# Optimization experiments

Hardware: AMD Instinct MI355X
Metric: run time of the kernel (lower is better)

The kernel has to match this reference:

```python
"""Two-layer hybrid diffusion backbone over latent tokens with a context prefix.

Layer 0 (even): RMSNorm + adaLN, one combined input projection split into
  (A) 2-D neighbourhood attention over the 64-wide latent grid (window
      min(8,ROWS) x 16, clamped at borders, learned per-head relative-position
      bias) whose latent queries also attend to all context keys in one softmax;
  (B) FNet mixing: real part of the 2-D DFT over (positions, group channels)
      for 8 channel groups, followed by a per-group linear map;
  concatenated into one output projection, gated residual.
Layer 1 (odd): RMSNorm + adaLN, short gated convolution y = W_out(B * conv3(C * v)).
Every layer: RMSNorm + adaLN + PEER product-key expert retrieval, gated residual.
Final RMSNorm.

Inputs: x (BATCH, SEQ, D_MODEL), c (BATCH, D_MODEL), ctx (BATCH, CTX_LEN, D_MODEL),
        c_ctx (D_MODEL,), plus weights. Output: (BATCH, SEQ, D_MODEL).
"""
import jax, jax.numpy as jnp
from jax import lax
import numpy as np

D_MODEL = 1024
BATCH = 16
SEQ = 2048
DEPTH = 2

GRID_W = 64
CTX_LEN = 256
HEAD_DIM = 64
NA_HEADS = 8
NA_WIDTH = NA_HEADS * HEAD_DIM
KH_MAX = 8
KW = 16
FN_GROUPS = 8
FN_GROUP_DIM = 64
FN_WIDTH = FN_GROUPS * FN_GROUP_DIM
AB_IN = 3 * NA_WIDTH + FN_WIDTH
AB_OUT = NA_WIDTH + FN_WIDTH
CONV_K = 3
PEER_HEADS = 8
PEER_NKEYS = 128
PEER_EXPERTS = PEER_NKEYS * PEER_NKEYS
PEER_DK = 256
PEER_DK_HALF = PEER_DK // 2
PEER_TOPK = 16
PEER_BLOCK = 128
EPS = 1e-6


def rmsnorm(x, g):
    x32 = x.astype(jnp.float32)
    y = x32 * lax.rsqrt(jnp.mean(x32 * x32, axis=-1, keepdims=True) + EPS)
    return y.astype(x.dtype) * g


def adaln_chunks(cvec, w, b):
    m = jax.nn.silu(cvec) @ w + b
    return jnp.split(m.reshape(-1, 1, m.shape[-1]), 6, axis=-1)


def modulate(x, shift, scale):
    return x * (1 + scale) + shift


def split_heads(t):
    b, n, _ = t.shape
    return t.reshape(b, n, NA_HEADS, HEAD_DIM)


def neighbourhood_attention(q, k, v, k_ctx, v_ctx, rpb):
    b, s, h, dh = q.shape
    rows = s // GRID_W
    kh = min(KH_MAX, rows)
    qg = (q * dh ** -0.5).reshape(b, rows, GRID_W, h, dh)
    kg = k.reshape(b, rows, GRID_W, h, dh)
    vg = v.reshape(b, rows, GRID_W, h, dh)
    cols = np.arange(GRID_W)
    col_start = np.clip(cols - KW // 2, 0, GRID_W - KW)
    in_win = (cols[None, :] >= col_start[:, None]) & (cols[None, :] < col_start[:, None] + KW)
    col_off = np.clip(cols[None, :] - cols[:, None] + KW - 1, 0, 2 * KW - 2)
    rpb32 = rpb.astype(jnp.float32)
    n_win = kh * GRID_W

    def row_step(r):
        start = jnp.clip(r - kh // 2, 0, rows - kh)
        q_r = lax.dynamic_index_in_dim(qg, r, axis=1, keepdims=False)
        k_b = lax.dynamic_slice_in_dim(kg, start, kh, axis=1)
        v_b = lax.dynamic_slice_in_dim(vg, start, kh, axis=1)
        row_off = start + jnp.arange(kh) - r + KH_MAX - 1
        bias = rpb32[:, row_off[:, None, None], col_off[None]]
        bias = jnp.where(in_win[None, None], bias, -jnp.inf).transpose(0, 2, 1, 3)
        s_win = jnp.einsum('bqhd,brkhd->bhqrk', q_r, k_b).astype(jnp.float32) + bias
        s_ctx = jnp.einsum('bqhd,blhd->bhql', q_r, k_ctx).astype(jnp.float32)
        logits = jnp.concatenate([s_win.reshape(b, h, GRID_W, n_win), s_ctx], axis=-1)
        p = jax.nn.softmax(logits, axis=-1).astype(v.dtype)
        p_win = p[..., :n_win].reshape(b, h, GRID_W, kh, GRID_W)
        p_ctx = p[..., n_win:]
        return (jnp.einsum('bhqrk,brkhd->bqhd', p_win, v_b)
                + jnp.einsum('bhql,blhd->bqhd', p_ctx, v_ctx))

    out = lax.map(row_step, jnp.arange(rows))
    return out.transpose(1, 0, 2, 3, 4).reshape(b, s, h * dh)


def context_attention(q, k, v):
    b, n, h, dh = q.shape
    s = jnp.einsum('bqhd,bkhd->bhqk', q * dh ** -0.5, k).astype(jnp.float32)
    p = jax.nn.softmax(s, axis=-1).astype(v.dtype)
    return jnp.einsum('bhqk,bkhd->bqhd', p, v).reshape(b, n, h * dh)


def fourier_mix(f, w):
    b, n, _ = f.shape
    fg = f.reshape(b, n, FN_GROUPS, FN_GROUP_DIM).astype(jnp.float32)
    spec = jnp.fft.fft2(fg, axes=(1, 3), norm="ortho").real.astype(f.dtype)
    return jnp.einsum('bngc,gce->bnge', spec, w).reshape(b, n, FN_WIDTH)


def ab_mixer(h, h_ctx, w_in, w_out, rpb, fn_w, ctx_out):
    q, k, v, f = jnp.split(h @ w_in, [NA_WIDTH, 2 * NA_WIDTH, 3 * NA_WIDTH], axis=-1)
    kc, vc = jnp.split(h_ctx @ w_in[:, NA_WIDTH:3 * NA_WIDTH], 2, axis=-1)
    kc, vc = split_heads(kc), split_heads(vc)
    a = neighbourhood_attention(split_heads(q), split_heads(k), split_heads(v), kc, vc, rpb)
    out = jnp.concatenate([a, fourier_mix(f, fn_w)], axis=-1) @ w_out
    if not ctx_out:
        return out, None
    qc = split_heads(h_ctx @ w_in[:, :NA_WIDTH])
    fc = h_ctx @ w_in[:, 3 * NA_WIDTH:]
    out_c = jnp.concatenate([context_attention(qc, kc, vc), fourier_mix(fc, fn_w)], axis=-1) @ w_out
    return out, out_c


def conv_mixer(h, w_in, conv_w, w_out):
    bg, cg, v = jnp.split(h @ w_in, 3, axis=-1)
    u = jnp.pad(cg * v, ((0, 0), (1, 1), (0, 0)))
    y = conv_w[0] * u[:, :-2] + conv_w[1] * u[:, 1:-1] + conv_w[2] * u[:, 2:]
    return (bg * y) @ w_out


def peer(h, w_q, keys, down, up):
    shape = h.shape
    blocks = h.reshape(-1, PEER_BLOCK, shape[-1])

    def block_fn(hb):
        t = hb.shape[0]
        q = (hb @ w_q).reshape(t, PEER_HEADS, 2, PEER_DK_HALF)
        s = jnp.einsum('thpk,hpnk->thpn', q, keys).astype(jnp.float32)
        vals, idx = lax.top_k(s, PEER_TOPK)
        cand = (vals[:, :, 0, :, None] + vals[:, :, 1, None, :]).reshape(t, PEER_HEADS, PEER_TOPK * PEER_TOPK)
        cand_idx = (idx[:, :, 0, :, None] * PEER_NKEYS + idx[:, :, 1, None, :]).reshape(t, PEER_HEADS, PEER_TOPK * PEER_TOPK)
        top_s, pos = lax.top_k(cand, PEER_TOPK)
        eidx = jnp.take_along_axis(cand_idx, pos, axis=-1)
        g = jax.nn.softmax(top_s, axis=-1)
        act = jax.nn.gelu(jnp.einsum('td,thkd->thk', hb, down[eidx]).astype(jnp.float32), approximate=False)
        w_e = (g * act).astype(hb.dtype)
        return jnp.einsum('thk,thkd->td', w_e, up[eidx])

    return lax.map(block_fn, blocks).reshape(shape)


def setup_inputs(seed: int = 0) -> dict:
    key = jax.random.key(seed)
    ks = jax.random.split(key, 20)
    n_even = (DEPTH + 1) // 2
    n_odd = DEPTH // 2
    D = D_MODEL

    def nrm(k, shape, scale):
        return jax.random.normal(k, shape, jnp.float32) * scale

    return {
        "x": nrm(ks[0], (BATCH, SEQ, D), 1.0),
        "c": nrm(ks[1], (BATCH, D), 1.0),
        "ctx": nrm(ks[2], (BATCH, CTX_LEN, D), 1.0),
        "c_ctx": nrm(ks[3], (D,), 1.0),
        "ada_w": nrm(ks[4], (DEPTH, D, 6 * D), 0.5 * D ** -0.5),
        "ada_b": nrm(ks[5], (DEPTH, 6 * D), 0.02),
        "norm1_g": 1.0 + nrm(ks[6], (DEPTH, D), 0.02),
        "norm2_g": 1.0 + nrm(ks[7], (DEPTH, D), 0.02),
        "final_g": 1.0 + nrm(ks[8], (D,), 0.02),
        "ab_w_in": nrm(ks[9], (n_even, D, AB_IN), D ** -0.5),
        "ab_w_out": nrm(ks[10], (n_even, AB_OUT, D), AB_OUT ** -0.5),
        "na_rpb": nrm(ks[11], (n_even, NA_HEADS, 2 * KH_MAX - 1, 2 * KW - 1), 0.2),
        "fn_w": nrm(ks[12], (n_even, FN_GROUPS, FN_GROUP_DIM, FN_GROUP_DIM), FN_GROUP_DIM ** -0.5),
        "cv_w_in": nrm(ks[13], (n_odd, D, 3 * D), D ** -0.5),
        "cv_w": nrm(ks[14], (n_odd, CONV_K, D), CONV_K ** -0.5),
        "cv_w_out": nrm(ks[15], (n_odd, D, D), D ** -0.5),
        "peer_w_q": nrm(ks[16], (DEPTH, D, PEER_HEADS * PEER_DK), D ** -0.5),
        "peer_keys": nrm(ks[17], (DEPTH, PEER_HEADS, 2, PEER_NKEYS, PEER_DK_HALF), PEER_DK_HALF ** -0.5),
        "peer_down": nrm(ks[18], (DEPTH, PEER_EXPERTS, D), D ** -0.5),
        "peer_up": nrm(ks[19], (DEPTH, PEER_EXPERTS, D), PEER_HEADS ** -0.5),
    }


def reference(x, c, ctx, c_ctx, ada_w, ada_b, norm1_g, norm2_g, final_g,
              ab_w_in, ab_w_out, na_rpb, fn_w, cv_w_in, cv_w, cv_w_out,
              peer_w_q, peer_keys, peer_down, peer_up):
    for i in range(DEPTH):
        even = i % 2 == 0
        upd_ctx = any(j % 2 == 0 for j in range(i + 1, DEPTH))
        sh1, sc1, g1, sh2, sc2, g2 = adaln_chunks(c, ada_w[i], ada_b[i])
        h = modulate(rmsnorm(x, norm1_g[i]), sh1, sc1)
        if even or upd_ctx:
            csh1, csc1, cg1, csh2, csc2, cg2 = adaln_chunks(c_ctx, ada_w[i], ada_b[i])
            hc = modulate(rmsnorm(ctx, norm1_g[i]), csh1, csc1)
        if even:
            e = i // 2
            out, out_c = ab_mixer(h, hc, ab_w_in[e], ab_w_out[e], na_rpb[e], fn_w[e], upd_ctx)
        else:
            o = i // 2
            out = conv_mixer(h, cv_w_in[o], cv_w[o], cv_w_out[o])
            out_c = conv_mixer(hc, cv_w_in[o], cv_w[o], cv_w_out[o]) if upd_ctx else None
        x = x + g1 * out
        x = x + g2 * peer(modulate(rmsnorm(x, norm2_g[i]), sh2, sc2),
                          peer_w_q[i], peer_keys[i], peer_down[i], peer_up[i])
        if upd_ctx:
            ctx = ctx + cg1 * out_c
            ctx = ctx + cg2 * peer(modulate(rmsnorm(ctx, norm2_g[i]), csh2, csc2),
                                   peer_w_q[i], peer_keys[i], peer_down[i], peer_up[i])
    return rmsnorm(x, final_g)
```

## Files before the change

kernel.hip:

```cpp
#include <hip/hip_runtime.h>
#include <cstdio>
#include <cstdint>

#ifndef MK_N_LAUNCHES
#define MK_N_LAUNCHES 1
#endif

#ifndef PROBE_PHASE
#define PROBE_PHASE (-1)
#endif
#ifndef PROBE_SUB
#define PROBE_SUB 0
#endif
#define NREP(k) ((PROBE_PHASE == (k)) ? 2 : 1)
#define LAS __attribute__((address_space(3)))
typedef unsigned short bf16;
typedef short bf16x8 __attribute__((ext_vector_type(8)));
typedef float f32x4 __attribute__((ext_vector_type(4)));
typedef unsigned u32x4 __attribute__((ext_vector_type(4)));
typedef unsigned u32x2 __attribute__((ext_vector_type(2)));
typedef __bf16 bf16v2 __attribute__((ext_vector_type(2)));

namespace pg8 {
#define PG8_LAS __attribute__((address_space(3)))
typedef unsigned short bf16_t;
constexpr int BM = 256, BK = 64, HALF = 128, HTB = HALF * BK * 2, STAGE_BYTES = 8 * HTB, NXCD = 8, WGM = 8;

__host__ __device__ __forceinline__ int lds_byte(int r, int c) { const int st = (r >> 4) * 2 + (c >> 5), rr = r & 15, cc = c & 31, ob = rr * 64 + cc * 2; return st * 1024 + (ob ^ (((ob >> 9) & 1) << 5)); }
__host__ __device__ __forceinline__ void stage_rc(int b, int& R, int& C) { const int st = b / 1024, sb = b % 1024, swz = sb ^ (((sb >> 9) & 1) << 5); R = (st >> 1) * 16 + swz / 64; C = (st & 1) * 32 + (swz % 64) / 2; }
__host__ __device__ __forceinline__ int perm32(int rho) { const int n = rho >> 4, i = rho & 15; return 8 * (i >> 2) + 4 * n + (i & 3); }

struct Unit { int pm, pn; };
struct Gemm { const bf16_t* A; const bf16_t* Bt; int M, N, K; };

struct StaticOrder {
    int nM, nN, nwg, G, c;
    __host__ __device__ void init(int M, int N, int G_, int c_) { nM = M / BM; nN = N / BM; nwg = nM * nN; G = G_; c = c_; }
    __host__ __device__ bool next(int i, Unit& u) const {
        const long L = (long)i * G + c; if (L >= nwg) return false;
        int wgid = (int)L; { const int q = nwg / NXCD, r = nwg % NXCD, xcd = wgid % NXCD, off = wgid / NXCD; wgid = (xcd < r ? xcd * (q + 1) : r * (q + 1) + (xcd - r) * q) + off; }
        const int nig = WGM * nN, gid = wgid / nig, fm = gid * WGM, gsz = (nM - fm) < WGM ? (nM - fm) : WGM;
        u.pm = fm + ((wgid % nig) % gsz); u.pn = (wgid % nig) / gsz; return true;
    }
    __device__ __forceinline__ void a_ready(const Unit&) const {}
    __device__ __forceinline__ void done(const Unit&) const {}
};

__device__ __forceinline__ unsigned cvt_pk_bf16(float lo, float hi) { unsigned r; asm volatile("v_cvt_pk_bf16_f32 %0, %1, %2" : "=v"(r) : "v"(lo), "v"(hi)); return r; }


struct EpiBf16 {
    static constexpr bool PERM = true, AFTER_DRAIN = false;
    bf16_t* O; int ldc; int nscale; float scale0;
    __device__ __forceinline__ void operator()(const f32x4 (&acc)[2][2][4][2], const Unit& u, int wr, int wc, int fr, int fq) const {
        const int row0 = u.pm * BM + wr * 64 + fr; const int col0 = u.pn * BM + wc * 32 + 8 * fq;
        const float sc = (u.pn < nscale) ? scale0 : 1.f;
#pragma unroll
        for (int ai = 0; ai < 2; ++ai)
#pragma unroll
            for (int m = 0; m < 4; ++m) { bf16_t* rowp = O + (size_t)(row0 + ai * HALF + m * 16) * ldc + col0;
#pragma unroll
                for (int bj = 0; bj < 2; ++bj) { f32x4 v0 = acc[ai][bj][m][0] * sc, v1 = acc[ai][bj][m][1] * sc;
                    u32x4 w; w.x = cvt_pk_bf16(v0[0], v0[1]); w.y = cvt_pk_bf16(v0[2], v0[3]); w.z = cvt_pk_bf16(v1[0], v1[1]); w.w = cvt_pk_bf16(v1[2], v1[3]);
                    *(u32x4*)(rowp + bj * HALF) = w; } }
    }
};
struct EpiCv {
    static constexpr bool PERM = true, AFTER_DRAIN = false;
    bf16_t* O;
    __device__ __forceinline__ void operator()(const f32x4 (&acc)[2][2][4][2], const Unit& u, int wr, int wc, int fr, int fq) const {
        const int row0 = u.pm * BM + wr * 64 + fr;
        if (u.pn < 4) {
            const int col0 = u.pn * BM + wc * 32 + 8 * fq;
#pragma unroll
            for (int ai = 0; ai < 2; ++ai)
#pragma unroll
                for (int m = 0; m < 4; ++m) { bf16_t* rowp = O + (size_t)(row0 + ai * HALF + m * 16) * 2048 + col0;
#pragma unroll
                    for (int bj = 0; bj < 2; ++bj) { const f32x4 v0 = acc[ai][bj][m][0], v1 = acc[ai][bj][m][1];
                        u32x4 w; w.x = cvt_pk_bf16(v0[0], v0[1]); w.y = cvt_pk_bf16(v0[2], v0[3]); w.z = cvt_pk_bf16(v1[0], v1[1]); w.w = cvt_pk_bf16(v1[2], v1[3]);
                        *(u32x4*)(rowp + bj * HALF) = w; } }
        } else {
            const int col0 = 1024 + (u.pn - 4) * HALF + wc * 32 + 8 * fq;
#pragma unroll
            for (int ai = 0; ai < 2; ++ai)
#pragma unroll
                for (int m = 0; m < 4; ++m) { const f32x4 v0 = acc[ai][0][m][0] * acc[ai][1][m][0], v1 = acc[ai][0][m][1] * acc[ai][1][m][1];
                    u32x4 w; w.x = cvt_pk_bf16(v0[0], v0[1]); w.y = cvt_pk_bf16(v0[2], v0[3]); w.z = cvt_pk_bf16(v1[0], v1[1]); w.w = cvt_pk_bf16(v1[2], v1[3]);
                    *(u32x4*)(O + (size_t)(row0 + ai * HALF + m * 16) * 2048 + col0) = w; }
        }
    }
};
struct EpiVF {
    static constexpr bool PERM = true, AFTER_DRAIN = false;
    bf16_t* VT; bf16_t* VTC; bf16_t* FT;
    __device__ __forceinline__ void operator()(const f32x4 (&acc)[2][2][4][2], const Unit& u, int wr, int wc, int fr, int fq) const {
        const int row0 = u.pm * BM + wr * 64 + fr; const int tok0 = u.pn * BM;
        const bool isf = u.pm >= 2, isctx = tok0 >= 32768;
        if (isf && isctx) return;
        bf16_t* base; int pitch, cbase;
        if (!isctx) { const int b = tok0 >> 11; pitch = 2048; cbase = (tok0 & 2047) + wc * 32 + 8 * fq; base = (isf ? FT : VT) + (size_t)b * 512 * 2048; }
        else { const int tc = tok0 - 32768; const int b = tc >> 8; pitch = 256; cbase = wc * 32 + 8 * fq; base = VTC + (size_t)b * 512 * 256; }
        const int rsub = isf ? 512 : 0;
#pragma unroll
        for (int ai = 0; ai < 2; ++ai)
#pragma unroll
            for (int m = 0; m < 4; ++m) { bf16_t* rowp = base + (size_t)(row0 + ai * HALF + m * 16 - rsub) * pitch + cbase;
#pragma unroll
                for (int bj = 0; bj < 2; ++bj) { const f32x4 v0 = acc[ai][bj][m][0], v1 = acc[ai][bj][m][1];
                    u32x4 w; w.x = cvt_pk_bf16(v0[0], v0[1]); w.y = cvt_pk_bf16(v0[2], v0[3]); w.z = cvt_pk_bf16(v1[0], v1[1]); w.w = cvt_pk_bf16(v1[2], v1[3]);
                    *(u32x4*)(rowp + bj * HALF) = w; } }
    }
};
struct EpiDft {
    static constexpr bool PERM = true, AFTER_DRAIN = false;
    bf16_t* A2;
    __device__ __forceinline__ void operator()(const f32x4 (&acc)[2][2][4][2], const Unit& u, int wr, int wc, int fr, int fq) const {
        const int kp0 = u.pm * BM + wr * 64 + fr; const int part = kp0 >> 10;
        const int bc0 = u.pn * BM; const int b = bc0 >> 9; const int ch0 = (bc0 & 511) + wc * 32 + 8 * fq;
        bf16_t* base = A2 + (size_t)b * 2048 * 1536 + 512 + part * 512 + ch0;
        const float sg = part ? -1.f : 1.f;
#pragma unroll
        for (int ai = 0; ai < 2; ++ai)
#pragma unroll
            for (int m = 0; m < 4; ++m) { const int k = (kp0 & 1023) + ai * HALF + m * 16; bf16_t* rowp = base + (size_t)k * 1536; bf16_t* mirp = base + (size_t)(2048 - k) * 1536;
#pragma unroll
                for (int bj = 0; bj < 2; ++bj) { const f32x4 v0 = acc[ai][bj][m][0], v1 = acc[ai][bj][m][1];
                    u32x4 w; w.x = cvt_pk_bf16(v0[0], v0[1]); w.y = cvt_pk_bf16(v0[2], v0[3]); w.z = cvt_pk_bf16(v1[0], v1[1]); w.w = cvt_pk_bf16(v1[2], v1[3]);
                    *(u32x4*)(rowp + bj * HALF) = w;
                    if (k > 0) { const f32x4 n0 = v0 * sg, n1 = v1 * sg; u32x4 x; x.x = cvt_pk_bf16(n0[0], n0[1]); x.y = cvt_pk_bf16(n0[2], n0[3]); x.z = cvt_pk_bf16(n1[0], n1[1]); x.w = cvt_pk_bf16(n1[2], n1[3]);
                        *(u32x4*)(mirp + bj * HALF) = x; } } }
    }
};
struct EpiRes {
    static constexpr bool PERM = false, AFTER_DRAIN = false;
    const float* base; float* out; const float* gate; int gpitch; float gsc;
    __device__ __forceinline__ void operator()(const f32x4 (&acc)[2][2][4][2], const Unit& u, int wr, int wc, int fr, int fq) const {
        const int row0 = u.pm * BM + wr * 64 + fr, col0 = u.pn * BM + wc * 32 + 4 * fq;
        const float* gp = gate + (size_t)((u.pm * BM) >> 11) * gpitch + col0;
        f32x4 gv[2][2];
#pragma unroll
        for (int bj = 0; bj < 2; ++bj)
#pragma unroll
            for (int n = 0; n < 2; ++n) gv[bj][n] = *(const f32x4*)(gp + bj * HALF + n * 16);
#pragma unroll
        for (int ai = 0; ai < 2; ++ai)
#pragma unroll
            for (int m = 0; m < 4; ++m) { const size_t off = (size_t)(row0 + ai * HALF + m * 16) * 1024 + col0;
#pragma unroll
                for (int bj = 0; bj < 2; ++bj)
#pragma unroll
                    for (int n = 0; n < 2; ++n) { const f32x4 bs = *(const f32x4*)(base + off + bj * HALF + n * 16);
                        *(f32x4*)(out + off + bj * HALF + n * 16) = bs + gv[bj][n] * acc[ai][bj][m][n] * gsc; }
                asm volatile("" ::: "memory"); }
    }
};

typedef int i32x4_t __attribute__((ext_vector_type(4)));
struct EpiQ8 {
    static constexpr bool PERM = true, AFTER_DRAIN = false, I8 = true;
    bf16_t* O; const float* hs; const float* wsc;
    __device__ __forceinline__ void operator()(const f32x4 (&acc)[2][2][4][2], const Unit& u, int wr, int wc, int fr, int fq) const {
        const int row0 = u.pm * BM + wr * 64 + fr, col0 = u.pn * BM + wc * 32 + 8 * fq;
        f32x4 cs[2][2];
#pragma unroll
        for (int bj = 0; bj < 2; ++bj)
#pragma unroll
            for (int n = 0; n < 2; ++n) cs[bj][n] = *(const f32x4*)(wsc + col0 + bj * HALF + n * 4) * (1.0f / 127.0f);
#pragma unroll
        for (int ai = 0; ai < 2; ++ai)
#pragma unroll
            for (int m = 0; m < 4; ++m) { const int row = row0 + ai * HALF + m * 16; const float rs = hs[2 * (size_t)row];
                bf16_t* rowp = O + (size_t)row * 2048 + col0;
#pragma unroll
                for (int bj = 0; bj < 2; ++bj) { const i32x4_t a0 = __builtin_bit_cast(i32x4_t, acc[ai][bj][m][0]), a1 = __builtin_bit_cast(i32x4_t, acc[ai][bj][m][1]);
                    f32x4 v0, v1;
#pragma unroll
                    for (int z = 0; z < 4; ++z) { v0[z] = (float)a0[z] * rs * cs[bj][0][z]; v1[z] = (float)a1[z] * rs * cs[bj][1][z]; }
                    u32x4 w; w.x = cvt_pk_bf16(v0[0], v0[1]); w.y = cvt_pk_bf16(v0[2], v0[3]); w.z = cvt_pk_bf16(v1[0], v1[1]); w.w = cvt_pk_bf16(v1[2], v1[3]);
                    *(u32x4*)(rowp + bj * HALF) = w; } }
    }
};

template <class E, class = void> struct epi_is_i8 { static constexpr bool value = false; };
template <class E> struct epi_is_i8<E, decltype((void)E::I8)> { static constexpr bool value = E::I8; };
template <class Epi, class Sched, bool ALIGN_EPI = false, bool SP2 = false>
__device__ __forceinline__ void gemm_phase(PG8_LAS unsigned char* lds, const Gemm g, const Sched& S, const Epi& E) {
    const int tid = threadIdx.x, wid = __builtin_amdgcn_readfirstlane(tid >> 6), lane = tid & 63, wr = wid >> 2, wc = wid & 3, fr = lane & 15, fq = lane >> 4;
    const int K = g.K, nt = K / BK;
    unsigned voffA[2], voffB[2];
#pragma unroll
    for (int i = 0; i < 2; ++i) { int R, C; stage_rc(tid * 16 + i * 8192, R, C); const int Rb = Epi::PERM ? ((R & ~31) + perm32(R & 31)) : R;
        voffA[i] = (unsigned)(R * K + C) * 2u; voffB[i] = (unsigned)(Rb * K + C) * 2u; }
    const size_t kstep = (size_t)(BK * 2);
    const size_t hstep = (size_t)HALF * K * 2;
    const size_t tstep = 2 * hstep;
    const unsigned ldsw = (unsigned)wid * 1024u;
    const int aoff = lds_byte(wr * 64 + fr, fq * 8), boff = lds_byte(wc * 32 + fr, fq * 8);
#define PG8_SA(b, h) (((b) * 2 + (h)) * HTB)
#define PG8_SB(b, h) ((4 + (b) * 2 + (h)) * HTB)
#define PG8_STAGE(bufoff, gbase, voff) do { _Pragma("unroll") for (int _i = 0; _i < 2; ++_i) \
        __builtin_amdgcn_global_load_lds((const unsigned*)((const char*)(gbase) + (voff)[_i]), (PG8_LAS unsigned*)(lds + (bufoff) + ldsw + _i * 8192), 16, 0, 0); } while (0)
#define PG8_LDA(dst, b, h) do { _Pragma("unroll") for (int m = 0; m < 4; ++m) _Pragma("unroll") for (int k = 0; k < 2; ++k) dst[m][k] = *(const PG8_LAS bf16x8*)(lds + PG8_SA(b, h) + aoff + m * 2048 + k * 1024); } while (0)
#define PG8_LDB(dst, b, h) do { _Pragma("unroll") for (int n = 0; n < 2; ++n) _Pragma("unroll") for (int k = 0; k < 2; ++k) dst[n][k] = *(const PG8_LAS bf16x8*)(lds + PG8_SB(b, h) + boff + n * 2048 + k * 1024); } while (0)
#define PG8_MMA(ai, bj, At, Bt) do { __builtin_amdgcn_s_setprio(1); _Pragma("unroll") for (int m = 0; m < 4; ++m) _Pragma("unroll") for (int n = 0; n < 2; ++n) _Pragma("unroll") for (int k = 0; k < 2; ++k) { \
        if constexpr (epi_is_i8<Epi>::value) acc[ai][bj][m][n] = __builtin_bit_cast(f32x4, __builtin_amdgcn_mfma_i32_16x16x64_i8(__builtin_bit_cast(i32x4_t, Bt[n][k]), __builtin_bit_cast(i32x4_t, At[m][k]), __builtin_bit_cast(i32x4_t, acc[ai][bj][m][n]), 0, 0, 0)); \
        else acc[ai][bj][m][n] = __builtin_amdgcn_mfma_f32_16x16x32_bf16(Bt[n][k], At[m][k], acc[ai][bj][m][n], 0, 0, 0); } __builtin_amdgcn_s_setprio(0); } while (0)
#define PG8_WAIT_V(n) asm volatile("s_waitcnt vmcnt(" #n ")" ::: "memory")
#define PG8_WAIT_L(n) asm volatile("s_waitcnt lgkmcnt(" #n ")" ::: "memory")
#define PG8_BAR __builtin_amdgcn_s_barrier()
#define PG8_SCHED __builtin_amdgcn_sched_barrier(0)
    Unit cur, nxt; int ui = 0;
    if (!S.next(0, cur)) return;
    f32x4 acc[2][2][4][2];
#pragma unroll
    for (int a = 0; a < 2; ++a)
#pragma unroll
        for (int b = 0; b < 2; ++b)
#pragma unroll
            for (int m = 0; m < 4; ++m)
#pragma unroll
                for (int n = 0; n < 2; ++n) acc[a][b][m][n] = (f32x4){0.f, 0.f, 0.f, 0.f};
    bf16x8 At[4][2], B0[2][2], B1[2][2];
    const char* cA = (const char*)g.A + (size_t)cur.pm * tstep; const char* cB = (const char*)g.Bt + (size_t)cur.pn * tstep;
    S.a_ready(cur);
    if constexpr (SP2) {
        PG8_STAGE(PG8_SB(0, 0), cB, voffB); PG8_STAGE(PG8_SB(0, 1), cB + hstep, voffB); PG8_STAGE(PG8_SA(0, 0), cA, voffA); PG8_STAGE(PG8_SA(0, 1), cA + hstep, voffA);
        if (wr == 1) PG8_BAR;
        PG8_WAIT_V(2); PG8_BAR;
        PG8_STAGE(PG8_SB(1, 0), cB + kstep, voffB); PG8_STAGE(PG8_SA(1, 0), cA + kstep, voffA); PG8_STAGE(PG8_SB(1, 1), cB + hstep + kstep, voffB);
        PG8_WAIT_V(6); PG8_BAR;
    } else {
        PG8_STAGE(PG8_SB(0, 0), cB, voffB); PG8_STAGE(PG8_SA(0, 0), cA, voffA); PG8_STAGE(PG8_SB(0, 1), cB + hstep, voffB); PG8_STAGE(PG8_SA(0, 1), cA + hstep, voffA);
        if (wr == 1) PG8_BAR;
        PG8_WAIT_V(4); PG8_BAR;
        PG8_STAGE(PG8_SB(1, 0), cB + kstep, voffB); PG8_STAGE(PG8_SA(1, 0), cA + kstep, voffA); PG8_STAGE(PG8_SB(1, 1), cB + hstep + kstep, voffB);
        PG8_WAIT_V(6); PG8_BAR;
    }
    for (;;) {
        const bool has_next = S.next(ui + 1, nxt);
        const char* nA = has_next ? (const char*)g.A + (size_t)nxt.pm * tstep : cA; const char* nB = has_next ? (const char*)g.Bt + (size_t)nxt.pn * tstep : cB;
        for (int t = 0; t < nt; t += 2) {
            const bool last = (t == nt - 2);
            const char* a1 = cA + (size_t)(t + 1) * kstep;
            const char* a2 = last ? nA : cA + (size_t)(t + 2) * kstep; const char* b2 = last ? nB : cB + (size_t)(t + 2) * kstep;
            const char* a3 = a2 + kstep; const char* b3 = b2 + kstep;
            if (last && has_next) S.a_ready(nxt);
            if constexpr (SP2) {
            PG8_LDB(B0, 0, 0); PG8_LDB(B1, 0, 1); PG8_SCHED; PG8_LDA(At, 0, 0); PG8_STAGE(PG8_SA(1, 1), a1 + hstep, voffA);
            PG8_WAIT_V(8); PG8_WAIT_L(0); PG8_BAR; PG8_MMA(0, 0, At, B0); PG8_MMA(0, 1, At, B1); PG8_BAR; PG8_SCHED;
            PG8_LDA(At, 0, 1); PG8_STAGE(PG8_SB(0, 0), b2, voffB); PG8_STAGE(PG8_SB(0, 1), b2 + hstep, voffB); PG8_STAGE(PG8_SA(0, 0), a2, voffA);
            PG8_WAIT_V(8); PG8_WAIT_L(0); PG8_BAR; PG8_MMA(1, 0, At, B0); PG8_MMA(1, 1, At, B1); PG8_BAR; PG8_SCHED;
            PG8_LDB(B0, 1, 0); PG8_LDB(B1, 1, 1); PG8_SCHED; PG8_LDA(At, 1, 0); PG8_STAGE(PG8_SA(0, 1), a2 + hstep, voffA);
            PG8_WAIT_V(8); PG8_WAIT_L(0); PG8_BAR; PG8_MMA(0, 0, At, B0); PG8_MMA(0, 1, At, B1); PG8_BAR; PG8_SCHED;
            PG8_LDA(At, 1, 1); PG8_STAGE(PG8_SB(1, 0), b3, voffB); PG8_STAGE(PG8_SB(1, 1), b3 + hstep, voffB); PG8_STAGE(PG8_SA(1, 0), a3, voffA);
            PG8_WAIT_V(8); PG8_WAIT_L(0); PG8_BAR; PG8_MMA(1, 0, At, B0); PG8_MMA(1, 1, At, B1); PG8_BAR; PG8_SCHED;
            } else {
            PG8_LDB(B0, 0, 0); PG8_SCHED; PG8_LDA(At, 0, 0); PG8_STAGE(PG8_SA(1, 1), a1 + hstep, voffA);
            PG8_WAIT_L(8); PG8_BAR; PG8_WAIT_L(0); PG8_MMA(0, 0, At, B0); PG8_BAR; PG8_SCHED;
            PG8_LDB(B1, 0, 1); PG8_STAGE(PG8_SB(0, 0), b2, voffB);
            PG8_BAR; PG8_WAIT_L(0); PG8_MMA(0, 1, At, B1); PG8_BAR;
            PG8_LDA(At, 0, 1); PG8_STAGE(PG8_SA(0, 0), a2, voffA);
            PG8_BAR; PG8_WAIT_L(0); PG8_MMA(1, 0, At, B0); PG8_BAR; PG8_SCHED;
            PG8_STAGE(PG8_SB(0, 1), b2 + hstep, voffB);
            PG8_WAIT_V(6); PG8_BAR; PG8_MMA(1, 1, At, B1); PG8_BAR;
            PG8_LDB(B0, 1, 0); PG8_SCHED; PG8_LDA(At, 1, 0); PG8_STAGE(PG8_SA(0, 1), a2 + hstep, voffA);
            PG8_WAIT_L(8); PG8_BAR; PG8_WAIT_L(0); PG8_MMA(0, 0, At, B0); PG8_BAR; PG8_SCHED;
            PG8_LDB(B1, 1, 1); PG8_STAGE(PG8_SB(1, 0), b3, voffB);
            PG8_BAR; PG8_WAIT_L(0); PG8_MMA(0, 1, At, B1); PG8_BAR;
            PG8_LDA(At, 1, 1); PG8_STAGE(PG8_SA(1, 0), a3, voffA);
            PG8_BAR; PG8_WAIT_L(0); PG8_MMA(1, 0, At, B0); PG8_BAR; PG8_SCHED;
            PG8_STAGE(PG8_SB(1, 1), b3 + hstep, voffB);
            PG8_WAIT_V(6); PG8_BAR; PG8_MMA(1, 1, At, B1); PG8_BAR;
            }
        }
        if constexpr (ALIGN_EPI) { if (wr == 0) PG8_BAR; }
        if constexpr (!Epi::AFTER_DRAIN) { E(acc, cur, wr, wc, fr, fq); S.done(cur); }
        if (!has_next) break;
#pragma unroll
        for (int a = 0; a < 2; ++a)
#pragma unroll
            for (int b = 0; b < 2; ++b)
#pragma unroll
                for (int m = 0; m < 4; ++m)
#pragma unroll
                    for (int n = 0; n < 2; ++n) acc[a][b][m][n] = (f32x4){0.f, 0.f, 0.f, 0.f};
        cur = nxt; cA = nA; cB = nB; ++ui;
        if constexpr (ALIGN_EPI) { if (wr == 1) PG8_BAR; }
    }
    PG8_WAIT_V(0);
    if constexpr (!ALIGN_EPI) { if (wr == 0) PG8_BAR; }
    PG8_BAR;
#undef PG8_SA
#undef PG8_SB
#undef PG8_STAGE
#undef PG8_LDA
#undef PG8_LDB
#undef PG8_MMA
#undef PG8_WAIT_V
#undef PG8_WAIT_L
#undef PG8_BAR
#undef PG8_SCHED
}
}

constexpr int NWAVES = 8;
constexpr int NB = 16, SEQ = 2048, D = 1024, NTOK = NB * SEQ, NCTX = NB * 256, NTT = NTOK + NCTX;
constexpr int N_PHASES = 16;
constexpr int N_LAUNCHES = MK_N_LAUNCHES;
static_assert(N_LAUNCHES == 1 || N_LAUNCHES == N_PHASES, "one launch, or one launch per phase");

constexpr size_t MiB = 1u << 20;
constexpr size_t WS_CTL = 0, CTL_ZERO_BYTES = 64 * 1024;
constexpr size_t WS_MOD = 1 * MiB;
constexpr size_t WS_WIN_T = 2 * MiB;
constexpr size_t WS_WOUT_T = 6 * MiB;
constexpr size_t WS_CVIN_T = 9 * MiB;
constexpr size_t WS_CVOUT_T = 15 * MiB;
constexpr size_t WS_WQ_T = 17 * MiB;
constexpr size_t WS_KEYS = 25 * MiB;
constexpr size_t WS_DFT = 28 * MiB;
constexpr size_t WS_TAB = 48 * MiB;
constexpr size_t WS_TSC = 96 * MiB;
constexpr size_t WS_HQ = 112 * MiB;
constexpr size_t WS_HS = 144 * MiB;
constexpr size_t WS_H = 176 * MiB;
constexpr size_t WS_R = 248 * MiB;
constexpr size_t WS_QK = WS_R;
constexpr size_t WS_VT = WS_R + 72 * MiB;
constexpr size_t WS_VTC = WS_R + 104 * MiB;
constexpr size_t WS_FT = WS_R + 108 * MiB;
constexpr size_t WS_A2 = WS_R + 140 * MiB;
constexpr size_t WS_PQ = WS_R;
constexpr size_t WS_SELE = WS_R + 128 * MiB;
constexpr size_t WS_SELG = WS_R + 144 * MiB;
constexpr size_t WS_HQ8 = WS_R + 160 * MiB;
constexpr size_t WS_BCV = WS_R;
constexpr size_t WS_SET = WS_R + 240 * MiB;
constexpr size_t WS_END = 512 * MiB;
static_assert(WS_A2 + (size_t)NTOK * 1536 * 2 <= WS_END, "ws map");
constexpr int CW_BAR = 4096;
constexpr int CW_COLMAX = 8192;

constexpr int RING_OFF = 0, RING_BYTES = 131072;
constexpr int LDSCTL_OFF = RING_BYTES, MISC_OFF = LDSCTL_OFF + 320;
constexpr int LDS_BYTES = 163840;

#define LDS_WAIT() asm volatile("s_waitcnt lgkmcnt(0)" ::: "memory")

__device__ __forceinline__ unsigned cvt_pk(float lo, float hi) { return pg8::cvt_pk_bf16(lo, hi); }
__device__ __forceinline__ float bf_lo(unsigned u) { return __uint_as_float(u << 16); }
__device__ __forceinline__ float bf_hi(unsigned u) { return __uint_as_float(u & 0xffff0000u); }

#define XB_TMO      128
#define XB_XCNT(j)  (256  + 64 * (j))
#define XB_XSUB(j)  (1280 + 64 * (j))
#define XB_XGEN(j)  (2304 + 64 * (j))
#define XB_TOP      3328
#define XB_TOPGEN   3392
#define XCD_BAR_WORDS 3456
#define XB_SPIN_CAP (1u << 22)
__device__ __forceinline__ unsigned xb_ld(unsigned* p)              { return __hip_atomic_load(p, __ATOMIC_RELAXED, __HIP_MEMORY_SCOPE_AGENT); }
__device__ __forceinline__ unsigned xb_add(unsigned* p, unsigned v) { return __hip_atomic_fetch_add(p, v, __ATOMIC_RELAXED, __HIP_MEMORY_SCOPE_AGENT); }
__device__ __forceinline__ unsigned xb_xcc_id() { return (unsigned)__builtin_amdgcn_s_getreg((3 << 11) | 20) & 0xFu; }
#define XB_SPIN(cond, bar) do { unsigned _sp = 0; while (cond) { __builtin_amdgcn_s_sleep(1); \
    if ((++_sp & 255u) == 0u) { if (xb_ld(&(bar)[XB_TMO])) break; if (_sp > XB_SPIN_CAP) { atomicAdd(&(bar)[XB_TMO], 1u); break; } } } } while (0)
struct XcdBarrier { unsigned* bar; unsigned x; volatile LAS unsigned* st; };
__device__ __forceinline__ XcdBarrier xcd_barrier_post(unsigned* bar, volatile LAS unsigned* st) {
    XcdBarrier b; b.bar = bar; b.x = xb_xcc_id(); b.st = st;
    if (threadIdx.x == 0) (void)xb_add(&bar[XB_XCNT(b.x)], 1u);
    return b;
}
__device__ __forceinline__ void xcd_barrier_complete(unsigned* bar, unsigned x, unsigned& nloc, unsigned& nx) {
    const unsigned G = gridDim.x * gridDim.y * gridDim.z;
    unsigned sum, cnt, mine, sp = 0u;
    for (;;) {
        sum = 0u; cnt = 0u; mine = 0u;
#pragma unroll
        for (unsigned j = 0; j < 16; ++j) { const unsigned c = xb_ld(&bar[XB_XCNT(j)]); sum += c; cnt += (c > 0u) ? 1u : 0u; mine = (j == x) ? c : mine; }
        if (sum == G) break;
        __builtin_amdgcn_s_sleep(1);
        if ((++sp & 255u) == 0u) { if (xb_ld(&bar[XB_TMO])) break; if (sp > XB_SPIN_CAP) { atomicAdd(&bar[XB_TMO], 1u); break; } }
    }
    nloc = mine > 0u ? mine : 1u; nx = cnt > 0u ? cnt : 1u;
}
__device__ __forceinline__ void xcd_barrier(const XcdBarrier& b) {
    asm volatile("s_waitcnt vmcnt(0)" ::: "memory");
    __syncthreads();
    if (threadIdx.x == 0) {
        unsigned* bar = b.bar;
        __builtin_amdgcn_s_waitcnt(0);
        unsigned nloc = b.st[0], nx = b.st[1];
        if (nloc == 0u) { xcd_barrier_complete(bar, b.x, nloc, nx); b.st[0] = nloc; b.st[1] = nx; }
        const unsigned old = xb_add(&bar[XB_XSUB(b.x)], 1u);
        const unsigned gen = old / nloc;
        if (old + 1u == (gen + 1u) * nloc) {
            __builtin_amdgcn_fence(__ATOMIC_RELEASE, "agent");
            asm volatile("s_waitcnt vmcnt(0)" ::: "memory");
            const unsigned og = xb_add(&bar[XB_TOP], 1u);
            const unsigned tg = og / nx;
            if (og + 1u == (tg + 1u) * nx) xb_add(&bar[XB_TOPGEN], 1u);
            else XB_SPIN(xb_ld(&bar[XB_TOPGEN]) == tg, bar);
            __builtin_amdgcn_fence(__ATOMIC_ACQUIRE, "agent");
            xb_add(&bar[XB_XGEN(b.x)], 1u);
            asm volatile("s_waitcnt vmcnt(0)" ::: "memory");
        } else {
            XB_SPIN(xb_ld(&bar[XB_XGEN(b.x)]) == gen, bar);
            __builtin_amdgcn_fence(__ATOMIC_ACQUIRE, "agent");
            asm volatile("s_waitcnt vmcnt(0)" ::: "memory");
        }
    }
    __syncthreads();
}

__device__ __forceinline__ float wave_sum(float v) {
#pragma unroll
    for (int o = 1; o < 64; o <<= 1) v += __shfl_xor(v, o);
    return v;
}

__device__ __forceinline__ void p0_transpose_item(const float* W, int N, bf16* WT, int ldt, LAS float* scr, int item, int lane, bool cvmap = false) {
    const int nblk = N / 32, kb = item / nblk, nb = item % nblk, k0 = 64 * kb, n0 = 32 * nb;
    int n0m = n0; if (cvmap && n0 >= 1024) { const int isv = n0 >= 2048, d = n0 - (isv ? 2048 : 1024); n0m = 1024 + 256 * (d >> 7) + 128 * isv + (d & 127); }
#pragma unroll 8
    for (int i = 0; i < 32; ++i) { const int kk = 2 * i + (lane >> 5); scr[kk * 33 + (lane & 31)] = W[(size_t)(k0 + kk) * N + n0 + (lane & 31)]; }
    LDS_WAIT(); asm volatile("" ::: "memory");
    const int c = lane & 7;
#pragma unroll
    for (int j = 0; j < 4; ++j) { const int n = (lane >> 3) + 8 * j; const LAS float* s = scr + (8 * c) * 33 + n;
        u32x4 o; o.x = cvt_pk(s[0 * 33], s[1 * 33]); o.y = cvt_pk(s[2 * 33], s[3 * 33]); o.z = cvt_pk(s[4 * 33], s[5 * 33]); o.w = cvt_pk(s[6 * 33], s[7 * 33]);
        *(u32x4*)(WT + (size_t)(n0m + n) * ldt + k0 + 8 * c) = o; }
    LDS_WAIT(); asm volatile("" ::: "memory");
}

__device__ __forceinline__ void adaln_item(const float* c, const float* cctx, const float* ada_w, const float* ada_b, float* mods, LAS float* lds, int u) {
    const int i = u / 96, n0 = (u % 96) * 64;
    LAS float* sc = lds;
    LAS float* red = lds + 17 * 1024;
    const int tid = threadIdx.x, lane = tid & 63, w = tid >> 6, kq = lane >> 4, cg = lane & 15;
    const int kb = w * 128 + kq * 32;
    const float* wp = ada_w + (size_t)i * 1024 * 6144 + (size_t)kb * 6144 + n0 + cg * 4;
    f32x4 wv[32];
#pragma unroll
    for (int j = 0; j < 32; ++j) wv[j] = *(const f32x4*)(wp + (size_t)j * 6144);
#pragma unroll 1
    for (int q0 = 0; q0 < 34; q0 += 17) { float cv[17];
#pragma unroll
      for (int q = 0; q < 17; ++q) { const int e = tid + 512 * (q0 + q); cv[q] = e < 16 * 1024 ? c[e] : cctx[e - 16 * 1024]; }
#pragma unroll
      for (int q = 0; q < 17; ++q) sc[tid + 512 * (q0 + q)] = cv[q] / (1.f + __expf(-cv[q])); }
    __syncthreads();
    f32x4 acc[17];
#pragma unroll
    for (int r = 0; r < 17; ++r) acc[r] = (f32x4){0.f, 0.f, 0.f, 0.f};
#pragma unroll
    for (int k0 = 0; k0 < 32; k0 += 8) {
#pragma unroll
        for (int r = 0; r < 17; ++r) {
            const f32x4 s0 = *(const LAS f32x4*)(sc + r * 1024 + kb + k0), s1 = *(const LAS f32x4*)(sc + r * 1024 + kb + k0 + 4);
            acc[r] += wv[k0 + 0] * s0.x; acc[r] += wv[k0 + 1] * s0.y; acc[r] += wv[k0 + 2] * s0.z; acc[r] += wv[k0 + 3] * s0.w;
            acc[r] += wv[k0 + 4] * s1.x; acc[r] += wv[k0 + 5] * s1.y; acc[r] += wv[k0 + 6] * s1.z; acc[r] += wv[k0 + 7] * s1.w;
        }
    }
#pragma unroll
    for (int r = 0; r < 17; ++r)
#pragma unroll
        for (int j = 0; j < 4; ++j) { float v = acc[r][j]; v += __shfl_xor(v, 16); v += __shfl_xor(v, 32); acc[r][j] = v; }
    if (kq == 0) {
#pragma unroll
        for (int r = 0; r < 17; ++r) *(LAS f32x4*)(red + (w * 17 + r) * 64 + cg * 4) = acc[r];
    }
    __syncthreads();
    for (int e = tid; e < 17 * 64; e += 512) { const int r = e >> 6, l = e & 63; float s = ada_b[i * 6144 + n0 + l];
#pragma unroll
        for (int g2 = 0; g2 < 8; ++g2) s += red[(g2 * 17 + r) * 64 + l];
        mods[(size_t)(i * 17 + r) * 6144 + n0 + l] = s; }
    __syncthreads();
}

__device__ __forceinline__ void wprime_item(const float* fn_w, const float* w_out, bf16* WOUT_T, LAS float* lds, int item) {
    const int g = item >> 4, n0 = (item & 15) * 64;
    LAS float* U = lds;
    LAS float* ctab = lds + 4096;
    const int tid = threadIdx.x, np = tid & 63, lg = __builtin_amdgcn_readfirstlane(tid >> 6);
    LAS float* FW = lds + 4096 + 64;
    if (tid < 64) ctab[tid] = cospif((float)tid * (1.f / 32.f));
    {
        float wv[64];
#pragma unroll
        for (int e = 0; e < 64; ++e) wv[e] = w_out[(size_t)(512 + 64 * g + e) * 1024 + n0 + np];
        { const f32x4* fp = (const f32x4*)(fn_w + (size_t)g * 4096) + tid * 2; const f32x4 f0 = fp[0], f1 = fp[1]; *(LAS f32x4*)(FW + tid * 8) = f0; *(LAS f32x4*)(FW + tid * 8 + 4) = f1; }
        __syncthreads();
#pragma unroll 2
        for (int l = lg * 8; l < lg * 8 + 8; ++l) { float s = 0.f; const LAS float* fr = FW + l * 64;
#pragma unroll
            for (int e4 = 0; e4 < 16; ++e4) { const f32x4 f = *(const LAS f32x4*)(fr + 4 * e4); s += f.x * wv[4 * e4] + f.y * wv[4 * e4 + 1] + f.z * wv[4 * e4 + 2] + f.w * wv[4 * e4 + 3]; }
            U[l * 64 + np] = s; }
    }
    __syncthreads();
    const float sN = 0.0027621358640099515f;
    const int n4 = tid & 15, rg = tid >> 4;
    f32x4 acc[4];
#pragma unroll
    for (int q = 0; q < 4; ++q) acc[q] = (f32x4){0.f, 0.f, 0.f, 0.f};
#pragma unroll 4
    for (int l = 0; l < 64; ++l) { const f32x4 uv = *(const LAS f32x4*)(U + l * 64 + n4 * 4);
#pragma unroll
        for (int q = 0; q < 4; ++q) { const int row = rg * 4 + q, part = row >> 6, cch = row & 63, m = (l * cch) & 63; acc[q] += uv * ctab[part ? ((m - 16) & 63) : m]; } }
#pragma unroll
    for (int q = 0; q < 4; ++q) { const int row = rg * 4 + q, part = row >> 6, cch = row & 63; const float sg = part ? -sN : sN;
#pragma unroll
        for (int j = 0; j < 4; ++j) WOUT_T[(size_t)(n0 + n4 * 4 + j) * 1536 + 512 + part * 512 + g * 64 + cch] = (bf16)(cvt_pk(acc[q][j] * sg, 0.f) & 0xffffu); }
    __syncthreads();
}

struct Args { const float* in[20]; float* out; unsigned char* ws; int ph_lo, ph_hi, li, pad; };

constexpr int CW_TABQ = 64;
__device__ __forceinline__ void phase_prep(const Args& a, LAS unsigned char* lds, int G, int wg, int rep, int part) {
#define PSUB(k) (rep == 0 || PROBE_SUB == 0 || PROBE_SUB == (k))
    const int tid = threadIdx.x, lane = tid & 63, wave = __builtin_amdgcn_readfirstlane(tid >> 6);
    unsigned char* ws = a.ws;
    if (PSUB(1) && part == 0) for (int u = wg; u < 192; u += G) adaln_item(a.in[1], a.in[3], a.in[4], a.in[5], (float*)(ws + WS_MOD), (LAS float*)lds, u);
    if (PSUB(1) && part == 0) for (int u = G - 1 - wg; u < 128; u += G) wprime_item(a.in[12], a.in[10], (bf16*)(ws + WS_WOUT_T), (LAS float*)lds, u);
    if (PSUB(2)) {
        LAS float* scr = (LAS float*)(lds + wave * 16384);
        const int gw = ((wg + G / 2) % G) * NWAVES + wave, NGW = G * NWAVES;
        constexpr int I_WIN = 16 * 64, I_WO = 8 * 32, I_CVI = 16 * 96, I_CVO = 16 * 32, I_WQ = 16 * 64;
        constexpr int NIT = I_WIN + I_WO + I_CVI + I_CVO + 2 * I_WQ;
        for (int it = gw; it < NIT; it += NGW) {
            if ((part == 0) != (it >= I_WIN + I_WO + I_CVI + I_CVO)) continue;
            int r = it;
            if (r < I_WIN) { p0_transpose_item(a.in[9], 2048, (bf16*)(ws + WS_WIN_T), 1024, scr, r, lane); continue; } r -= I_WIN;
            if (r < I_WO) { p0_transpose_item(a.in[10], 1024, (bf16*)(ws + WS_WOUT_T), 1536, scr, r, lane); continue; } r -= I_WO;
            if (r < I_CVI) { p0_transpose_item(a.in[13], 3072, (bf16*)(ws + WS_CVIN_T), 1024, scr, r, lane, true); continue; } r -= I_CVI;
            if (r < I_CVO) { p0_transpose_item(a.in[15], 1024, (bf16*)(ws + WS_CVOUT_T), 1024, scr, r, lane); continue; } r -= I_CVO;
            {
              const int L = r >= I_WQ ? 1 : 0, it2 = r - L * I_WQ, kb = it2 / 64, nb = it2 % 64;
              const float* wp = a.in[16] + ((size_t)L * 1024 + kb * 64 + (lane >> 5) * 32) * 2048 + nb * 32 + (lane & 31); float am = 0.f;
#pragma unroll 8
              for (int k = 0; k < 32; ++k) am = fmaxf(am, fabsf(wp[(size_t)k * 2048]));
              am = fmaxf(am, __shfl_xor(am, 32));
              if (lane < 32) atomicMax((unsigned*)(ws + WS_CTL) + CW_COLMAX + L * 2048 + nb * 32 + lane, __float_as_uint(am)); }
        }
    }
    __syncthreads();
    if (PSUB(3) && part == 1) {
        LAS float* tab = (LAS float*)lds;
        for (int m = tid; m < 2048; m += 512) tab[m] = cospif((float)m * (1.f / 1024.f));
        __syncthreads();
        bf16* DFT = (bf16*)(ws + WS_DFT);
        for (int item = wg * 512 + tid; item < 2048 * 256; item += G * 512) {
            const int kp = item >> 8, n0 = (item & 255) * 8, k = kp & 1023, sh = (kp >> 10) ? 512 : 0;
            float v[8];
#pragma unroll
            for (int j = 0; j < 8; ++j) v[j] = tab[(k * (n0 + j) - sh) & 2047];
            u32x4 o; o.x = cvt_pk(v[0], v[1]); o.y = cvt_pk(v[2], v[3]); o.z = cvt_pk(v[4], v[5]); o.w = cvt_pk(v[6], v[7]);
            *(u32x4*)(DFT + (size_t)kp * 2048 + n0) = o;
        }
    }
    if (PSUB(4) && part == 1) {
        const size_t gt = (size_t)wg * 512 + tid, NT = (size_t)G * 512;
        const f32x4* s = (const f32x4*)a.in[17]; u32x2* d = (u32x2*)(ws + WS_KEYS);
        for (size_t i = gt; i < (size_t)2 * 8 * 2 * 128 * 128 / 4; i += NT) { const f32x4 x = s[i]; u32x2 o; o.x = cvt_pk(x[0], x[1]); o.y = cvt_pk(x[2], x[3]); d[i] = o; }
    }
#undef PSUB
}

__device__ __forceinline__ void norm_rows4(const float* xrow, const float* g, const float* sh, const float* sc, bf16* orow, unsigned char* hq, unsigned char* hq8, float* hs, int lane) {
    f32x4 v[4][4];
#pragma unroll
    for (int q = 0; q < 4; ++q)
#pragma unroll
        for (int j = 0; j < 4; ++j) v[q][j] = ((const f32x4*)(xrow + q * 1024))[lane + 64 * j];
    f32x4 gsc[4], gsh[4];
#pragma unroll
    for (int j = 0; j < 4; ++j) { const f32x4 gg = ((const f32x4*)g)[lane + 64 * j], a = ((const f32x4*)sh)[lane + 64 * j], b = ((const f32x4*)sc)[lane + 64 * j]; gsc[j] = gg * (b + 1.0f); gsh[j] = a; }
    float s[4];
#pragma unroll
    for (int q = 0; q < 4; ++q) { s[q] = 0.f;
#pragma unroll
        for (int j = 0; j < 4; ++j) s[q] += (v[q][j].x * v[q][j].x + v[q][j].y * v[q][j].y) + (v[q][j].z * v[q][j].z + v[q][j].w * v[q][j].w); }
#pragma unroll
    for (int o = 1; o < 64; o <<= 1)
#pragma unroll
        for (int q = 0; q < 4; ++q) s[q] += __shfl_xor(s[q], o);
    float am[4];
#pragma unroll
    for (int q = 0; q < 4; ++q) { const float r = 1.0f / sqrtf(s[q] * (1.f / 1024.f) + 1e-6f); am[q] = 0.f;
#pragma unroll
        for (int j = 0; j < 4; ++j) { const f32x4 y = (v[q][j] * r) * gsc[j] + gsh[j]; v[q][j] = y;
            am[q] = fmaxf(am[q], fmaxf(fmaxf(fabsf(y.x), fabsf(y.y)), fmaxf(fabsf(y.z), fabsf(y.w))));
            if (orow) { u32x2 w; w.x = cvt_pk(y.x, y.y); w.y = cvt_pk(y.z, y.w); ((u32x2*)(orow + q * 1024))[lane + 64 * j] = w; } } }
    if (hq) {
#pragma unroll
        for (int o = 1; o < 64; o <<= 1)
#pragma unroll
            for (int q = 0; q < 4; ++q) am[q] = fmaxf(am[q], __shfl_xor(am[q], o));
        float qs[4];
#pragma unroll
        for (int q = 0; q < 4; ++q) { const float inv = am[q] > 0.f ? 119.0f / am[q] : 0.f; qs[q] = 0.f;
            unsigned char* hqr = hq + q * 1024; unsigned char* h8r = hq8 + q * 1024;
#pragma unroll
            for (int j = 0; j < 4; ++j) { unsigned whi = 0u, wlo = 0u, w8 = 0u;
#pragma unroll
                for (int z = 0; z < 4; ++z) { const int q8 = (int)rintf(v[q][j][z] * inv); const int hi = (q8 + 8) >> 4, lo = q8 - 16 * hi; qs[q] += (float)q8;
                    whi |= ((unsigned)hi & 15u) << (4 * z); wlo |= ((unsigned)lo & 15u) << (4 * z); w8 |= ((unsigned)q8 & 255u) << (8 * z); }
                ((unsigned short*)hqr)[lane + 64 * j] = (unsigned short)whi; ((unsigned short*)(hqr + 512))[lane + 64 * j] = (unsigned short)wlo; ((unsigned*)h8r)[lane + 64 * j] = w8; } }
#pragma unroll
        for (int o = 1; o < 64; o <<= 1)
#pragma unroll
            for (int q = 0; q < 4; ++q) qs[q] += __shfl_xor(qs[q], o);
        if (lane == 0) {
#pragma unroll
            for (int q = 0; q < 4; ++q) { hs[2 * q] = am[q] * (1.0f / 119.0f); hs[2 * q + 1] = qs[q]; } }
    }
}
__device__ __forceinline__ void phase_norm(const float* xsrc, const float* ctx, const float* gvec, const float* modsL, int c0, bf16* H, unsigned char* HQ, unsigned char* HQ8, float* HS, int G, int wg) {
    const int lane = threadIdx.x & 63, wave = __builtin_amdgcn_readfirstlane(threadIdx.x >> 6);
    const int gw = wg * NWAVES + wave, NGW = G * NWAVES;
    const int nrows = ctx ? NTT : NTOK;
#pragma unroll 1
    for (int m = 4 * gw; m < nrows; m += 4 * NGW) {
        const float* xr; int mr;
        if (m < NTOK) { xr = xsrc + (size_t)m * D; mr = m >> 11; } else { xr = ctx + (size_t)(m - NTOK) * D; mr = 16; }
        const float* mp = modsL + (size_t)mr * 6144 + c0 * 1024;
        norm_rows4(xr, gvec, mp, mp + 1024, H ? H + (size_t)m * D : nullptr, HQ ? HQ + (size_t)m * 1024 : nullptr, HQ8 + (size_t)m * 1024, HS + 2 * (size_t)m, lane);
    }
}

__device__ __forceinline__ void wq8_transpose_item(const float* W, const float* colmax, unsigned char* WT8, LAS float* scr, int item, int lane) {
    const int kb = item / 64, nb = item % 64, k0 = 64 * kb, n0 = 32 * nb;
#pragma unroll 8
    for (int i = 0; i < 32; ++i) { const int kk = 2 * i + (lane >> 5); scr[kk * 33 + (lane & 31)] = W[(size_t)(k0 + kk) * 2048 + n0 + (lane & 31)]; }
    LDS_WAIT(); asm volatile("" ::: "memory");
    const int c = lane & 7;
#pragma unroll
    for (int j = 0; j < 4; ++j) { const int n = (lane >> 3) + 8 * j; const LAS float* sp = scr + (8 * c) * 33 + n;
        const float cm = colmax[n0 + n], inv = cm > 0.f ? 127.0f / cm : 0.f;
        unsigned w0 = 0u, w1 = 0u;
#pragma unroll
        for (int z = 0; z < 4; ++z) { w0 |= ((unsigned)(int)rintf(sp[z * 33] * inv) & 255u) << (8 * z); w1 |= ((unsigned)(int)rintf(sp[(4 + z) * 33] * inv) & 255u) << (8 * z); }
        u32x2 o; o.x = w0; o.y = w1;
        *(u32x2*)(WT8 + (size_t)(n0 + n) * 1024 + k0 + 8 * c) = o; }
    LDS_WAIT(); asm volatile("" ::: "memory");
}
__device__ __forceinline__ void phase_wq8(const float* wq, const float* colmax, unsigned char* WQ8, LAS unsigned char* lds, int G, int wg) {
    const int lane = threadIdx.x & 63, wave = __builtin_amdgcn_readfirstlane(threadIdx.x >> 6);
    LAS float* scr = (LAS float*)(lds + wave * 16384);
    for (int it = wg * NWAVES + wave; it < 2 * 1024; it += G * NWAVES) { const int L = it >> 10;
        wq8_transpose_item(wq + (size_t)L * 1024 * 2048, colmax + L * 2048, WQ8 + (size_t)L * 2048 * 1024, scr, it & 1023, lane); }
}

typedef float f32x16 __attribute__((ext_vector_type(16)));
struct AttnRaw { u32x4 k[4]; u32x4 v[4]; };
constexpr int ATT_KPITCH = 144, ATT_VPITCH = 72, ATT_WAVE_LDS = 32 * ATT_KPITCH + 64 * ATT_VPITCH;
__device__ __forceinline__ void na_load_raw(AttnRaw& f, const bf16* QK, const bf16* VT, const bf16* VTC, int b, int h, int t, int nrows, int sr0, int c32, int lane) {
    const bf16* kp; const bf16* vp; size_t vpitch;
    if (t < nrows) { const int kr = sr0 + t;
        kp = QK + ((size_t)b * 2048 + kr * 64 + c32 + (lane >> 3)) * 1024 + 512 + h * 64 + (lane & 7) * 8;
        vp = VT + (size_t)(b * 512 + h * 64 + (lane >> 2)) * 2048 + kr * 64 + c32 + (lane & 3) * 8; vpitch = 2048; }
    else { const int u = t - nrows;
        kp = QK + ((size_t)NTOK + b * 256 + 32 * u + (lane >> 3)) * 1024 + 512 + h * 64 + (lane & 7) * 8;
        vp = VTC + (size_t)(b * 512 + h * 64 + (lane >> 2)) * 256 + 32 * u + (lane & 3) * 8; vpitch = 256; }
#pragma unroll
    for (int q = 0; q < 4; ++q) { f.k[q] = *(const u32x4*)(kp + (size_t)q * 8 * 1024); f.v[q] = *(const u32x4*)(vp + (size_t)q * 16 * vpitch); }
}
__device__ __forceinline__ void na_stage(const AttnRaw& f, LAS unsigned char* kl, LAS unsigned char* vl, int lane) {
#pragma unroll
    for (int q = 0; q < 4; ++q) {
        *(LAS u32x4*)(kl + (8 * q + (lane >> 3)) * ATT_KPITCH + (lane & 7) * 16) = f.k[q];
        LAS unsigned char* vd = vl + (16 * q + (lane >> 2)) * ATT_VPITCH + (lane & 3) * 16;
        u32x2 lo, hi2; lo.x = f.v[q].x; lo.y = f.v[q].y; hi2.x = f.v[q].z; hi2.y = f.v[q].w;
        *(LAS u32x2*)vd = lo; *(LAS u32x2*)(vd + 8) = hi2;
    }
}
__device__ __forceinline__ void na_attn32_wave(const bf16* QK, const bf16* VT, const bf16* VTC, const LAS float* rpl, LAS unsigned char* wl, bf16* A2, int b, int h, int r0, int qb, int lane) {
    const int j = lane & 31, hi = lane >> 5;
    const int c0 = qb * 16;
    const int c32 = qb == 0 ? 0 : (qb == 1 ? 8 : (qb == 2 ? 24 : 32));
    const int qrow = r0 + (j >> 4), cq = c0 + (j & 15);
    const int srq = min(max(qrow - 4, 0), 24), cs = min(max(cq - 8, 0), 48);
    const int sr0 = min(max(r0 - 4, 0), 24), sr1 = min(max(r0 - 3, 0), 24);
    const int nrows = sr1 + 8 - sr0, ntiles = nrows + 8;
    const size_t tq = (size_t)b * 2048 + qrow * 64 + cq;
    LAS unsigned char* kl = wl; LAS unsigned char* vl = wl + 32 * ATT_KPITCH;
    bf16x8 qf[4];
#pragma unroll
    for (int ks = 0; ks < 4; ++ks) qf[ks] = *(const bf16x8*)(QK + tq * 1024 + h * 64 + 16 * ks + 8 * hi);
    f32x16 o0, o1;
#pragma unroll
    for (int v = 0; v < 16; ++v) { o0[v] = 0.f; o1[v] = 0.f; }
    float m_run = -1e30f, l_run = 0.f;
    AttnRaw raw;
    na_load_raw(raw, QK, VT, VTC, b, h, 0, nrows, sr0, c32, lane);
#pragma unroll 2
    for (int t = 0; t < ntiles; ++t) {
        na_stage(raw, kl, vl, lane);
        if (t + 1 < ntiles) na_load_raw(raw, QK, VT, VTC, b, h, t + 1, nrows, sr0, c32, lane);
        f32x16 sv;
#pragma unroll
        for (int v = 0; v < 16; ++v) sv[v] = 0.f;
#pragma unroll
        for (int ks = 0; ks < 4; ++ks) { const bf16x8 kf = *(const LAS bf16x8*)(kl + j * ATT_KPITCH + (2 * ks + hi) * 16);
            sv = __builtin_amdgcn_mfma_f32_32x32x16_bf16(kf, qf[ks], sv, 0, 0, 0); }
        if (t < nrows) {
            const int kr = sr0 + t;
            const bool rok = (kr >= srq) && (kr < srq + 8);
            const LAS float* rrow = rpl + min(max(kr - qrow + 7, 0), 14) * 31;
#pragma unroll
            for (int v = 0; v < 16; ++v) { const int kc = c32 + 8 * (v >> 2) + 4 * hi + (v & 3); const bool ok = rok && (kc >= cs) && (kc < cs + 16);
                const float bias = rrow[min(max(kc - cq + 15, 0), 30)];
                sv[v] = ok ? sv[v] + bias : -INFINITY; }
        }
        float mx = sv[0];
#pragma unroll
        for (int v = 1; v < 16; ++v) mx = fmaxf(mx, sv[v]);
        mx = fmaxf(mx, __shfl_xor(mx, 32));
        const float m_new = fmaxf(m_run, mx);
        const float alpha = __expf(m_run - m_new);
        float ps = 0.f;
#pragma unroll
        for (int v = 0; v < 16; ++v) { const float p = __expf(sv[v] - m_new); sv[v] = p; ps += p; }
        l_run = l_run * alpha + ps; m_run = m_new;
#pragma unroll
        for (int v = 0; v < 16; ++v) { o0[v] *= alpha; o1[v] *= alpha; }
#pragma unroll
        for (int st = 0; st < 2; ++st) {
            u32x4 pw; pw.x = cvt_pk(sv[8 * st], sv[8 * st + 1]); pw.y = cvt_pk(sv[8 * st + 2], sv[8 * st + 3]); pw.z = cvt_pk(sv[8 * st + 4], sv[8 * st + 5]); pw.w = cvt_pk(sv[8 * st + 6], sv[8 * st + 7]);
            const bf16x8 pf = __builtin_bit_cast(bf16x8, pw);
#pragma unroll
            for (int dt = 0; dt < 2; ++dt) {
                const LAS unsigned char* vr = vl + (32 * dt + j) * ATT_VPITCH + 32 * st + 8 * hi;
                const u32x2 lo = *(const LAS u32x2*)vr, h2 = *(const LAS u32x2*)(vr + 16);
                u32x4 vw; vw.x = lo.x; vw.y = lo.y; vw.z = h2.x; vw.w = h2.y;
                if (dt == 0) o0 = __builtin_amdgcn_mfma_f32_32x32x16_bf16(__builtin_bit_cast(bf16x8, vw), pf, o0, 0, 0, 0);
                else o1 = __builtin_amdgcn_mfma_f32_32x32x16_bf16(__builtin_bit_cast(bf16x8, vw), pf, o1, 0, 0, 0);
            }
        }
    }
    l_run += __shfl_xor(l_run, 32);
    const float inv = 1.0f / l_run;
    bf16* orow = A2 + tq * 1536 + h * 64 + 4 * hi;
#pragma unroll
    for (int g = 0; g < 4; ++g) {
        u32x2 w; w.x = cvt_pk(o0[4 * g] * inv, o0[4 * g + 1] * inv); w.y = cvt_pk(o0[4 * g + 2] * inv, o0[4 * g + 3] * inv); *(u32x2*)(orow + 8 * g) = w;
        w.x = cvt_pk(o1[4 * g] * inv, o1[4 * g + 1] * inv); w.y = cvt_pk(o1[4 * g + 2] * inv, o1[4 * g + 3] * inv); *(u32x2*)(orow + 32 + 8 * g) = w;
    }
}

__device__ __forceinline__ int f2key(float f) { const int b = (int)__float_as_uint(f); return b ^ ((b >> 31) & 0x7fffffff); }
__device__ __forceinline__ float key2f(int k) { return __uint_as_float((unsigned)(k ^ ((k >> 31) & 0x7fffffff))); }
__device__ __forceinline__ void ce_desc(int& a, int& b) { const int t = max(a, b); b = min(a, b); a = t; }
template <int N> __device__ __forceinline__ void bitonic_sort_desc(int (&v)[N]) {
#pragma unroll
    for (int k = 2; k <= N; k <<= 1) {
#pragma unroll
        for (int j = k >> 1; j > 0; j >>= 1) {
#pragma unroll
            for (int i = 0; i < N; ++i) { const int l = i ^ j; if (l > i) { if ((i & k) == 0) ce_desc(v[i], v[l]); else ce_desc(v[l], v[i]); } }
        }
    }
}
template <int N> __device__ __forceinline__ void bitonic_merge_desc(int (&v)[N]) {
#pragma unroll
    for (int j = N >> 1; j > 0; j >>= 1) {
#pragma unroll
        for (int i = 0; i < N; ++i) { const int l = i ^ j; if (l > i) ce_desc(v[i], v[l]); }
    }
}
constexpr int TOPK_LDS_PER_WAVE = 16 * 52 * 4;
constexpr int TOPK_KROW = 136;
__device__ __forceinline__ void peer_topk_wave(const bf16x8 (&qfa)[2][4], const LAS bf16* KL, int* sel_e, float* sel_g, int t0, int h, int lane, LAS int* scr) {
    const int fr = lane & 15, fq = lane >> 4;
    int top[2][16];
#pragma unroll
    for (int p = 0; p < 2; ++p) {
        int lo[16], hi[16];
#pragma unroll
        for (int t = 0; t < 8; ++t) {
            f32x4 av = (f32x4){0.f, 0.f, 0.f, 0.f};
#pragma unroll
            for (int ks = 0; ks < 4; ++ks) { const bf16x8 kf = *(const LAS bf16x8*)(KL + (p * 128 + t * 16 + fr) * TOPK_KROW + ks * 32 + fq * 8);
                av = __builtin_amdgcn_mfma_f32_16x16x32_bf16(kf, qfa[p][ks], av, 0, 0, 0); }
#pragma unroll
            for (int j = 0; j < 4; ++j) { const int n = 16 * t + 4 * fq + j; const int key = (f2key(av[j]) & ~127) | n;
                if (t < 4) lo[4 * t + j] = key; else hi[4 * (t - 4) + j] = key; }
        }
        bitonic_sort_desc<16>(lo); bitonic_sort_desc<16>(hi);
#pragma unroll
        for (int i = 0; i < 16; ++i) lo[i] = max(lo[i], hi[15 - i]);
        bitonic_merge_desc<16>(lo);
#pragma unroll
        for (int x = 16; x <= 32; x <<= 1) {
#pragma unroll
            for (int i = 0; i < 16; ++i) hi[i] = __shfl_xor(lo[15 - i], x);
#pragma unroll
            for (int i = 0; i < 16; ++i) lo[i] = max(lo[i], hi[i]);
            bitonic_merge_desc<16>(lo);
        }
#pragma unroll
        for (int i = 0; i < 16; ++i) top[p][i] = lo[i];
    }
    const bool b0 = (fq & 1) != 0, b1 = (fq & 2) != 0;
    const int gbase = b1 ? (b0 ? 42 : 29) : (b0 ? 16 : 0);
    LAS int* tb = scr + fr * 52;
    int g0[16];
    {
        constexpr signed char TI[4][16] = {{0,0,0,0,0,0,0,0,0,0,0,0,0,0,0,0}, {1,1,1,1,1,1,1,1,2,2,2,2,2,-1,-1,-1}, {3,3,3,3,4,4,4,5,5,6,6,7,7,-1,-1,-1}, {8,9,10,11,12,13,14,15,-1,-1,-1,-1,-1,-1,-1,-1}};
        constexpr signed char TJ[4][16] = {{0,1,2,3,4,5,6,7,8,9,10,11,12,13,14,15}, {0,1,2,3,4,5,6,7,0,1,2,3,4,-1,-1,-1}, {0,1,2,3,0,1,2,0,1,0,1,0,1,-1,-1,-1}, {0,0,0,0,0,0,0,0,-1,-1,-1,-1,-1,-1,-1,-1}};
#pragma unroll
        for (int sl = 0; sl < 16; ++sl) {
            const int ka0 = top[0][TI[0][sl]], ka1 = top[0][TI[1][sl] < 0 ? 0 : TI[1][sl]], ka2 = top[0][TI[2][sl] < 0 ? 0 : TI[2][sl]], ka3 = top[0][TI[3][sl] < 0 ? 0 : TI[3][sl]];
            const int kb0 = top[1][TJ[0][sl]], kb1 = top[1][TJ[1][sl] < 0 ? 0 : TJ[1][sl]], kb2 = top[1][TJ[2][sl] < 0 ? 0 : TJ[2][sl]], kb3 = top[1][TJ[3][sl] < 0 ? 0 : TJ[3][sl]];
            const int ka = b1 ? (b0 ? ka3 : ka2) : (b0 ? ka1 : ka0), kb = b1 ? (b0 ? kb3 : kb2) : (b0 ? kb1 : kb0);
            const bool pad = b1 ? (b0 ? (TI[3][sl] < 0) : (TI[2][sl] < 0)) : (b0 ? (TI[1][sl] < 0) : false);
            const int key = (f2key(key2f(ka) + key2f(kb)) & ~63) | (49 - gbase - sl);
            g0[sl] = pad ? (int)0x80000000 : key;
            tb[pad ? 51 : gbase + sl] = (ka & 127) * 128 + (kb & 127);
        }
    }
    bitonic_sort_desc<16>(g0);
#pragma unroll
    for (int x = 16; x <= 32; x <<= 1) {
        int hi2[16];
#pragma unroll
        for (int i = 0; i < 16; ++i) hi2[i] = __shfl_xor(g0[15 - i], x);
#pragma unroll
        for (int i = 0; i < 16; ++i) g0[i] = max(g0[i], hi2[i]);
        bitonic_merge_desc<16>(g0);
    }
    int kmax = g0[0];
#pragma unroll
    for (int i = 1; i < 16; ++i) kmax = max(kmax, g0[i]);
    const float mx = key2f(kmax);
    float wv[16]; float sum = 0.f;
#pragma unroll
    for (int i = 0; i < 16; ++i) { wv[i] = __expf(key2f(g0[i]) - mx); sum += wv[i]; }
    const float inv = 1.0f / sum;
    LDS_WAIT(); asm volatile("" ::: "memory");
    int we[16];
#pragma unroll
    for (int i = 0; i < 16; ++i) we[i] = tb[49 - (g0[i] & 63)];
    if (fq == 0) {
        int* ep = sel_e + ((size_t)(t0 + fr) * 8 + h) * 16; float* gp = sel_g + ((size_t)(t0 + fr) * 8 + h) * 16;
#pragma unroll
        for (int rd = 0; rd < 16; ++rd) { ep[rd] = we[rd]; gp[rd] = wv[rd] * inv; }
    }
    LDS_WAIT(); asm volatile("" ::: "memory");
}

__device__ __forceinline__ void phase_topk(LAS unsigned char* lds, const bf16* Q, const bf16* KEYS, int* sel_e, float* sel_g, const float* tdown, const float* tup, unsigned char* tab4, float* tsc, int G, int wg) {
    const int tid = threadIdx.x, lane = tid & 63, wave = __builtin_amdgcn_readfirstlane(tid >> 6), fr = lane & 15, fq = lane >> 4;
    LAS bf16* KL = (LAS bf16*)lds;
    LAS int* scr = (LAS int*)(lds + 2 * 128 * TOPK_KROW * 2 + wave * TOPK_LDS_PER_WAVE);
    const int nh = (G % 8 == 0) ? 1 : 8;
#pragma unroll 1
    for (int hh = 0; hh < nh; ++hh) {
        const int h = (nh == 1) ? (wg & 7) : hh;
        const int nwh = (nh == 1) ? (G >> 3) : G, wi = (nh == 1) ? (wg >> 3) : wg;
        __syncthreads();
        for (int p = tid; p < 4096; p += 512) { const int row = p >> 4, c16 = p & 15;
            *(LAS u32x4*)(KL + row * TOPK_KROW + c16 * 8) = *(const u32x4*)(KEYS + (size_t)(h * 256 + row) * 128 + c16 * 8); }
        __syncthreads();
        int b = wave * nwh + wi;
        bf16x8 qn[2][4];
        if (b < 2048) {
#pragma unroll
            for (int p = 0; p < 2; ++p)
#pragma unroll
                for (int ks = 0; ks < 4; ++ks) qn[p][ks] = *(const bf16x8*)(Q + (size_t)(b * 16 + fr) * 2048 + h * 256 + p * 128 + ks * 32 + fq * 8);
        }
        const int gw = wg * NWAVES + wave, NGW = G * NWAVES;
        int trow = (hh == 0) ? gw : 32768;
#define TOPK_ROW_PTR(R) ((const f32x4*)((((R) < 16384) ? tdown : tup) + (size_t)((R) & 16383) * 1024) + lane * 4)
#define TOPK_ROW_STORE(R, X) do { u32x2 pk; float scv; \
            if ((R) < 16384) {     \
                float ss = 0.f, am = 0.f; \
                _Pragma("unroll") for (int q = 0; q < 4; ++q) { ss += (X[q][0] * X[q][0] + X[q][1] * X[q][1]) + (X[q][2] * X[q][2] + X[q][3] * X[q][3]); \
                    am = fmaxf(am, fmaxf(fmaxf(fabsf(X[q][0]), fabsf(X[q][1])), fmaxf(fabsf(X[q][2]), fabsf(X[q][3])))); } \
                ss = wave_sum(ss); _Pragma("unroll") for (int o = 1; o < 64; o <<= 1) am = fmaxf(am, __shfl_xor(am, o)); \
                scv = fmaxf(0.35f * sqrtf(ss * (1.0f / 1024.0f)), am * (1.0f / 16.0f)); const float inv = scv > 0.f ? 1.0f / scv : 0.f; \
                unsigned w0 = 0u, w1 = 0u; \
                _Pragma("unroll") for (int q = 0; q < 4; ++q) _Pragma("unroll") for (int z = 0; z < 4; ++z) { \
                    const int cd = min(max((int)floorf(X[q][z] * inv), -8), 7); const unsigned nb = (unsigned)cd & 15u; \
                    if (q < 2) w0 |= nb << (4 * (4 * q + z)); else w1 |= nb << (4 * (4 * (q - 2) + z)); } \
                pk.x = w0; pk.y = w1; \
            } else {               \
                float am = 0.f; \
                _Pragma("unroll") for (int q = 0; q < 4; ++q) am = fmaxf(am, fmaxf(fmaxf(fabsf(X[q][0]), fabsf(X[q][1])), fmaxf(fabsf(X[q][2]), fabsf(X[q][3])))); \
                _Pragma("unroll") for (int o = 1; o < 64; o <<= 1) am = fmaxf(am, __shfl_xor(am, o)); \
                const float inv = am > 0.f ? 6.0f / am : 0.f; unsigned p0 = 0u, p1 = 0u; \
                p0 = __builtin_amdgcn_cvt_scalef32_pk_fp4_f32(p0, X[0][0] * inv, X[0][1] * inv, 1.0f, 0); p0 = __builtin_amdgcn_cvt_scalef32_pk_fp4_f32(p0, X[0][2] * inv, X[0][3] * inv, 1.0f, 1); \
                p0 = __builtin_amdgcn_cvt_scalef32_pk_fp4_f32(p0, X[1][0] * inv, X[1][1] * inv, 1.0f, 2); p0 = __builtin_amdgcn_cvt_scalef32_pk_fp4_f32(p0, X[1][2] * inv, X[1][3] * inv, 1.0f, 3); \
                p1 = __builtin_amdgcn_cvt_scalef32_pk_fp4_f32(p1, X[2][0] * inv, X[2][1] * inv, 1.0f, 0); p1 = __builtin_amdgcn_cvt_scalef32_pk_fp4_f32(p1, X[2][2] * inv, X[2][3] * inv, 1.0f, 1); \
                p1 = __builtin_amdgcn_cvt_scalef32_pk_fp4_f32(p1, X[3][0] * inv, X[3][1] * inv, 1.0f, 2); p1 = __builtin_amdgcn_cvt_scalef32_pk_fp4_f32(p1, X[3][2] * inv, X[3][3] * inv, 1.0f, 3); \
                pk.x = p0; pk.y = p1; scv = am * (1.0f / 6.0f); } \
            *((u32x2*)(tab4 + (((R) < 16384) ? (size_t)0 : (size_t)8 * MiB) + (size_t)(lane >> 4) * (2 * MiB) + (size_t)((R) & 16383) * 128) + (lane & 15)) = pk; \
            if (lane == 0) tsc[R] = scv; } while (0)
#pragma unroll 1
        for (; b < 2048; b += 8 * nwh) {
            f32x4 tx0[4], tx1[4]; const int ra = trow, rb = trow + NGW; const bool t0 = ra < 32768, t1 = rb < 32768;
            if (t0) { const f32x4* sp = TOPK_ROW_PTR(ra);
#pragma unroll
                for (int q = 0; q < 4; ++q) tx0[q] = sp[q]; }
            if (t1) { const f32x4* sp = TOPK_ROW_PTR(rb);
#pragma unroll
                for (int q = 0; q < 4; ++q) tx1[q] = sp[q]; }
            bf16x8 qc[2][4];
#pragma unroll
            for (int p = 0; p < 2; ++p)
#pragma unroll
                for (int ks = 0; ks < 4; ++ks) qc[p][ks] = qn[p][ks];
            const int bn = b + 8 * nwh;
            if (bn < 2048) {
#pragma unroll
                for (int p = 0; p < 2; ++p)
#pragma unroll
                    for (int ks = 0; ks < 4; ++ks) qn[p][ks] = *(const bf16x8*)(Q + (size_t)(bn * 16 + fr) * 2048 + h * 256 + p * 128 + ks * 32 + fq * 8);
            }
            peer_topk_wave(qc, KL, sel_e, sel_g, b * 16, h, lane, scr);
            if (t0) TOPK_ROW_STORE(ra, tx0);
            if (t1) TOPK_ROW_STORE(rb, tx1);
            trow += 2 * NGW;
        }
#pragma unroll 1
        for (; trow < 32768; trow += NGW) { f32x4 tx0[4]; const f32x4* sp = TOPK_ROW_PTR(trow);
#pragma unroll
            for (int q = 0; q < 4; ++q) tx0[q] = sp[q];
            TOPK_ROW_STORE(trow, tx0); }
#undef TOPK_ROW_PTR
#undef TOPK_ROW_STORE
    }
}

typedef float f32x2 __attribute__((ext_vector_type(2)));
template <int CTRL> __device__ __forceinline__ float dppf(float v) { return __uint_as_float((unsigned)__builtin_amdgcn_update_dpp(0, (int)__float_as_uint(v), CTRL, 0xf, 0xf, true)); }
typedef int i32x8 __attribute__((ext_vector_type(8)));
constexpr int GA_SE_OFF = 0, GA_AW_OFF = 32768;
constexpr int GA_IMG_OFF = 0, GA_IMG_WAVE = 16384;
constexpr int GA_WA_OFF = 131072 + 1024, GA_WS_OFF = GA_WA_OFF + 24576;
static_assert(GA_IMG_OFF + 8 * GA_IMG_WAVE <= LDSCTL_OFF && GA_WS_OFF + 512 <= LDS_BYTES, "gather LDS map");
typedef __amdgpu_buffer_rsrc_t brsrc_t;
__device__ __forceinline__ brsrc_t ga_rsrc(const unsigned char* tab) { return __builtin_amdgcn_make_buffer_rsrc((void*)tab, 0, 8 << 20, 0x00020000); }
__device__ __forceinline__ void ga_issue8(u32x4 (&rw)[8], brsrc_t tab, const LAS unsigned short* sep, unsigned so) {
#pragma unroll
    for (int i = 0; i < 8; ++i) { const unsigned e = sep[8 * i]; rw[i] = __builtin_amdgcn_raw_buffer_load_b128(tab, (int)((e << 7) + so), 0, 0); }
}
__device__ __forceinline__ void ga_down8(u32x4 (&rw)[8], const u32x4 hhi, const u32x4 hlo, LAS float* awp, bool c0, brsrc_t tab, const LAS unsigned short* sepn, unsigned son) {
    float d[8];
#pragma unroll
    for (int i = 0; i < 8; ++i) { int ahi = 0, alo = 0;
        const unsigned en = sepn[8 * i];
#pragma unroll
        for (int q = 0; q < 4; ++q) { ahi = __builtin_amdgcn_sdot8((int)rw[i][q], (int)hhi[q], ahi, false); alo = __builtin_amdgcn_sdot8((int)rw[i][q], (int)hlo[q], alo, false); }
        d[i] = (float)(ahi * 16 + alo);
        rw[i] = __builtin_amdgcn_raw_buffer_load_b128(tab, (int)((en << 7) + son), 0, 0);
        __builtin_amdgcn_sched_barrier(0); }
#pragma unroll
    for (int i = 0; i < 8; ++i) d[i] += dppf<0xB1>(d[i]);
#pragma unroll
    for (int i = 0; i < 8; ++i) d[i] += dppf<0x4E>(d[i]);
#pragma unroll
    for (int i = 0; i < 8; ++i) d[i] += dppf<0x141>(d[i]);
    if (c0) { float o[8];
#pragma unroll
        for (int i = 0; i < 8; ++i) o[i] = awp[8 * i];
#pragma unroll
        for (int i = 0; i < 8; ++i) awp[8 * i] = o[i] + d[i]; }
}
template <bool FINAL>
__device__ __forceinline__ void ga_norm16(float* xout, bf16* H, const float* ng, const float* modsN, const size_t t0, const int lane) {
    f32x4 gsc[4], gsh[4];
#pragma unroll
    for (int j = 0; j < 4; ++j) { const f32x4 gg = ((const f32x4*)ng)[lane + 64 * j];
        if (FINAL) { gsc[j] = gg; gsh[j] = (f32x4){0.f, 0.f, 0.f, 0.f}; }
        else { const float* mp = modsN + (size_t)(t0 >> 11) * 6144; const f32x4 a = ((const f32x4*)mp)[lane + 64 * j], b = ((const f32x4*)(mp + 1024))[lane + 64 * j]; gsc[j] = gg * (b + 1.0f); gsh[j] = a; } }
#pragma unroll 1
    for (int tg = 0; tg < 16; tg += 4) {
        f32x4 xv[4][4];
#pragma unroll
        for (int q = 0; q < 4; ++q)
#pragma unroll
            for (int j = 0; j < 4; ++j) xv[q][j] = ((const f32x4*)(xout + (t0 + tg + q) * 1024))[lane + 64 * j];
        float ss[4];
#pragma unroll
        for (int q = 0; q < 4; ++q) { ss[q] = 0.f;
#pragma unroll
            for (int j = 0; j < 4; ++j) ss[q] += (xv[q][j].x * xv[q][j].x + xv[q][j].y * xv[q][j].y) + (xv[q][j].z * xv[q][j].z + xv[q][j].w * xv[q][j].w); }
#pragma unroll
        for (int o = 1; o < 64; o <<= 1)
#pragma unroll
            for (int q = 0; q < 4; ++q) ss[q] += __shfl_xor(ss[q], o);
#pragma unroll
        for (int q = 0; q < 4; ++q) { const float rn = 1.0f / sqrtf(ss[q] * (1.f / 1024.f) + 1e-6f); const size_t t = t0 + tg + q;
            if (FINAL) {
#pragma unroll
                for (int j = 0; j < 4; ++j) ((f32x4*)(xout + t * 1024))[lane + 64 * j] = xv[q][j] * rn * gsc[j];
            } else { u32x2* o8 = (u32x2*)(H + t * 1024) + lane;
#pragma unroll
                for (int j = 0; j < 4; ++j) { const f32x4 y = (xv[q][j] * rn) * gsc[j] + gsh[j]; u32x2 w; w.x = cvt_pk(y.x, y.y); w.y = cvt_pk(y.z, y.w); o8[64 * j] = w; } } }
    }
}
template <bool FINAL>
__device__ __forceinline__ void phase_gather(LAS unsigned char* lds, bf16* H, const unsigned char* HQ, const float* HS, const int* sel_e, const float* sel_g, const unsigned char* down4, const unsigned char* up4, const float* sdown, const float* sup,
                                             const float* modsL, float* xout, const float* ng, const float* modsN, int G, int wg, int mode) {
    const bool dummy = (mode & 1) != 0;
    const int tid = threadIdx.x, lane = tid & 63, wave = __builtin_amdgcn_readfirstlane(tid >> 6);
    const int r = lane >> 3, c = lane & 7;
    LAS unsigned short* SE = (LAS unsigned short*)(lds + GA_SE_OFF);
    LAS float* AW = (LAS float*)(lds + GA_AW_OFF);
#pragma unroll 1
    for (int blk = wg; blk < NTOK / 128; blk += G) {
        const int tb = blk * 128;
        for (int i = tid; i < 128 * 128 / 4; i += 512) { typedef int i32x4 __attribute__((ext_vector_type(4))); const i32x4 e = ((const i32x4*)(sel_e + (size_t)tb * 128))[i];
            u32x2 w; w.x = (unsigned)e.x | ((unsigned)e.y << 16); w.y = (unsigned)e.z | ((unsigned)e.w << 16); ((LAS u32x2*)SE)[i] = w;
            ((LAS f32x4*)AW)[i] = (f32x4){0.f, 0.f, 0.f, 0.f}; }
        __syncthreads();
        const LAS unsigned short* sew = SE + wave * 2048 + r;
        LAS float* aww = AW + wave * 2048 + r;
        unsigned char* const setw = (unsigned char*)sel_e + (WS_SET - WS_SELE) + ((size_t)tb + wave * 16) * 256 + r * 16;
#pragma unroll
        for (int p = c; p < 32; p += 8) { const LAS unsigned short* sp = sew + (p >> 1) * 128 + 64 * (p & 1);
            u32x4 w; w.x = (unsigned)sp[0] | ((unsigned)sp[8] << 16); w.y = (unsigned)sp[16] | ((unsigned)sp[24] << 16); w.z = (unsigned)sp[32] | ((unsigned)sp[40] << 16); w.w = (unsigned)sp[48] | ((unsigned)sp[56] << 16);
            *(u32x4*)(setw + p * 128) = w; }
        if (!(mode & 4)) {
            u32x4 r0[8], r1[8]; u32x4 hn0, hn1;
            const brsrc_t rsd = ga_rsrc(down4);
            const unsigned char* hqw = HQ + ((size_t)tb + wave * 16) * 1024 + c * 16;
            ga_issue8(r0, rsd, sew, (unsigned)(c * 16)); ga_issue8(r1, rsd, sew + 64, (unsigned)(c * 16));
            hn0 = *(const u32x4*)hqw; hn1 = *(const u32x4*)(hqw + 512);
            asm volatile("" :: "v"(hn0), "v"(hn1));
#pragma unroll 1
            for (int it = 0; it < 64; ++it) {
                const u32x4 hhi = hn0, hlo = hn1;
                const int i1 = (it + 1) & 63; const unsigned so1 = ((unsigned)(i1 >> 4) << 21) + (unsigned)(c * 16);
                { const unsigned char* hx = hqw + (size_t)(i1 & 15) * 1024 + (i1 >> 4) * 128; hn0 = *(const u32x4*)hx; hn1 = *(const u32x4*)(hx + 512); }
                __builtin_amdgcn_sched_barrier(0);
                ga_down8(r0, hhi, hlo, aww + (it & 15) * 128, c == 0, rsd, sew + (i1 & 15) * 128, so1);
                ga_down8(r1, hhi, hlo, aww + (it & 15) * 128 + 64, c == 0, rsd, sew + (i1 & 15) * 128 + 64, so1);
                asm volatile("" :: "v"(hn0), "v"(hn1));
            }
        }
        float wr[32];
#pragma unroll 16
        for (int j = 0; j < 32; ++j) { const int idx = wave * 2048 + j * 64 + lane; const unsigned e = SE[idx]; const float* hsp = HS + 2 * ((size_t)tb + (idx >> 7)); const float x = (AW[idx] + 0.5f * hsp[1]) * (sdown[e] * hsp[0]);
            const float g = sel_g[(size_t)tb * 128 + idx]; wr[j] = dummy ? 0.f : ((mode & 2) ? -g : g) * 0.5f * x * (1.0f + erff(x * 0.70710678118654752f)) * sup[e]; }
        __syncthreads();
        {
            LAS unsigned char* WA = lds + GA_WA_OFF + wave * 3072; LAS float* WS = (LAS float*)(lds + GA_WS_OFF) + wave * 16;
#pragma unroll
            for (int tk = 0; tk < 16; ++tk) {
                float m = fmaxf(fabsf(wr[2 * tk]), fabsf(wr[2 * tk + 1]));
#pragma unroll
                for (int o = 1; o < 64; o <<= 1) m = fmaxf(m, __shfl_xor(m, o));
                const float inv = m > 0.f ? 6.0f / m : 0.f;
                if (lane == 0) WS[tk] = m * (1.0f / 6.0f);
#pragma unroll
                for (int hf = 0; hf < 2; ++hf) {
                    const float y = wr[2 * tk + hf] * inv;
                    const unsigned p1 = __builtin_amdgcn_cvt_scalef32_pk_fp4_f32(0u, y, 0.f, 1.0f, 0) & 15u; const float v1 = __builtin_amdgcn_cvt_scalef32_pk_f32_fp4(p1, 1.0f, 0)[0];
                    const float r1 = (y - v1) * 4.0f;
                    const unsigned p2 = __builtin_amdgcn_cvt_scalef32_pk_fp4_f32(0u, r1, 0.f, 1.0f, 0) & 15u; const float v2 = __builtin_amdgcn_cvt_scalef32_pk_f32_fp4(p2, 1.0f, 0)[0];
                    const float r2 = (r1 - v2) * 4.0f;
                    const unsigned p3 = __builtin_amdgcn_cvt_scalef32_pk_fp4_f32(0u, r2, 0.f, 1.0f, 0) & 15u;
                    const unsigned mine = p1 | (p2 << 8) | (p3 << 16);
                    const unsigned other = (unsigned)__builtin_amdgcn_update_dpp(0, (int)mine, 0xB1, 0xf, 0xf, true);
                    const unsigned both = mine | (other << 4);
                    if ((lane & 1) == 0) { LAS unsigned char* wp = WA + tk * 192 + hf * 96 + (lane >> 1);
                        wp[0] = (unsigned char)both; wp[32] = (unsigned char)(both >> 8); wp[64] = (unsigned char)(both >> 16); }
                }
            }
        }
        if (!(mode & 8)) {
            LAS unsigned char* img = lds + GA_IMG_OFF + wave * GA_IMG_WAVE;
            const int ir = 4 * (lane >> 5) + ((lane >> 3) & 1), rr = lane & 7;
            const unsigned rdo = (unsigned)(1024 * ir + 128 * rr + 8 * ((lane >> 4) & 1) + 16 * ((rr >> 1) | ((ir & 1) << 2)));
            const LAS unsigned char* WA = lds + GA_WA_OFF + wave * 3072 + (lane >> 5) * 16 + (lane & 31) * 32;
            const LAS float* WS = (const LAS float*)(lds + GA_WS_OFF) + wave * 16;
            const bool arow = (lane & 31) < 3;
            const brsrc_t rsu = ga_rsrc(up4);
            const unsigned ce16 = 16u * (unsigned)(c ^ (r >> 1));
            const unsigned char* const setr = setw;
#define GA_DMA8(se, buf, so) do { _Pragma("unroll") for (int i = 0; i < 8; ++i) { const unsigned en = ((i & 1) ? ((se)[i >> 1] >> 16) : ((se)[i >> 1] & 0xffffu)); \
                __builtin_amdgcn_raw_ptr_buffer_load_lds(rsu, (__attribute__((address_space(3))) void*)(img + (buf) * 8192 + i * 1024), 16, (int)((en << 7) + ((so) ^ (64u * (i & 1)))), 0, 0, 0); } } while (0)
#define GA_WAITV(n) asm volatile("s_waitcnt vmcnt(" #n ")" ::: "memory")
            const unsigned rda = (unsigned)(__UINTPTR_TYPE__)img + rdo, waa = (unsigned)(__UINTPTR_TYPE__)WA;
            float wsv; { const unsigned a = (unsigned)(__UINTPTR_TYPE__)(WS + (lane & 15)); asm volatile("ds_read_b32 %0, %1\n\ts_waitcnt lgkmcnt(0)" : "=v"(wsv) : "v"(a) : "memory"); }
            u32x4 seA = *(const u32x4*)setr, seB = *(const u32x4*)(setr + 128);
            { const u32x4 seC = *(const u32x4*)(setr + 256);
                GA_DMA8(seA, 0, ce16); GA_DMA8(seB, 1, ce16); seA = seC; }
            float acc8[8], x0[4], g0[4];
#pragma unroll 1
            for (int it = 0; it < 64; ++it) {
                const size_t t = (size_t)tb + wave * 16 + (it & 15); const int col = (it >> 4) * 256 + 128 * (lane >> 5) + (lane & 31);
                float* xp = xout + t * 1024 + col;
#pragma unroll
                for (int hf = 0; hf < 2; ++hf) {
                    if (hf == 0) { if (it == 0) GA_WAITV(8); else GA_WAITV(12); } else GA_WAITV(8);
                    __builtin_amdgcn_sched_barrier(0);
                    typedef int i32x2_t __attribute__((ext_vector_type(2)));
                    i32x2_t b0[8], b1[8]; u32x4 wa;
                    { const unsigned a = waa + (unsigned)((it & 15) * 192 + hf * 96); asm volatile("ds_read_b128 %0, %1" : "=v"(wa) : "v"(a) : "memory"); }
#pragma unroll
                    for (int cb = 0; cb < 8; ++cb) { const unsigned a = (rda ^ (unsigned)(16 * cb)) + (unsigned)(hf * 8192);
                        asm volatile("ds_read_b64_tr_b4 %0, %1" : "=v"(b0[cb]) : "v"(a) : "memory");
                        asm volatile("ds_read_b64_tr_b4 %0, %1 offset:2048" : "=v"(b1[cb]) : "v"(a) : "memory"); }
                    asm volatile("s_waitcnt lgkmcnt(0)" : "+v"(b0[0]), "+v"(b0[1]), "+v"(b0[2]), "+v"(b0[3]), "+v"(b0[4]), "+v"(b0[5]), "+v"(b0[6]), "+v"(b0[7]) :: "memory");
                    asm volatile("" : "+v"(b1[0]), "+v"(b1[1]), "+v"(b1[2]), "+v"(b1[3]), "+v"(b1[4]), "+v"(b1[5]), "+v"(b1[6]), "+v"(b1[7]) :: "memory");
                    asm volatile("" : "+v"(wa) :: "memory");
                    __builtin_amdgcn_sched_barrier(0);
                    const int itn = (it + 1) & 63; const unsigned son = ((unsigned)(itn >> 4) << 21) + ce16;
                    if (hf == 0) { const float* gp = modsL + (size_t)(t >> 11) * 6144 + 5 * 1024 + col;
#pragma unroll
                        for (int j = 0; j < 4; ++j) { x0[j] = xp[32 * j]; g0[j] = gp[32 * j]; }
                        seB = *(const u32x4*)(setr + (size_t)(itn & 15) * 256 + 128);
                        __builtin_amdgcn_sched_barrier(0);
                        GA_DMA8(seA, 0, son);
                    } else {
                        seA = *(const u32x4*)(setr + (size_t)((it + 2) & 15) * 256);
                        __builtin_amdgcn_sched_barrier(0);
                        GA_DMA8(seB, 1, son);
                    }
                    __builtin_amdgcn_sched_barrier(0);
                    i32x8 av; av[0] = arow ? (int)wa[0] : 0; av[1] = arow ? (int)wa[1] : 0; av[2] = arow ? (int)wa[2] : 0; av[3] = arow ? (int)wa[3] : 0; av[4] = 0; av[5] = 0; av[6] = 0; av[7] = 0;
#pragma unroll
                    for (int cb = 0; cb < 8; ++cb) {
                        i32x8 bv; bv[0] = b0[cb][0]; bv[1] = b0[cb][1]; bv[2] = b1[cb][0]; bv[3] = b1[cb][1]; bv[4] = 0; bv[5] = 0; bv[6] = 0; bv[7] = 0;
                        f32x16 dz;
#pragma unroll
                        for (int v = 0; v < 16; ++v) dz[v] = 0.f;
                        dz = __builtin_amdgcn_mfma_scale_f32_32x32x64_f8f6f4(av, bv, dz, 4, 4, 0, 0x7f7f7f7f, 0, 0x7f7f7f7f);
                        const float sdz = dz[0] + 0.25f * dz[1] + 0.0625f * dz[2];
                        acc8[cb] = hf ? acc8[cb] + sdz : sdz;
                    }
                    asm volatile("" : "+v"(acc8[0]), "+v"(acc8[1]), "+v"(acc8[2]), "+v"(acc8[3]), "+v"(acc8[4]), "+v"(acc8[5]), "+v"(acc8[6]), "+v"(acc8[7]));
                    if (hf == 1) { const float sw = __builtin_bit_cast(float, __builtin_amdgcn_readlane(__builtin_bit_cast(int, wsv), it & 15));
#pragma unroll
                        for (int j = 0; j < 4; ++j) { const u32x2 p = __builtin_amdgcn_permlane32_swap(__float_as_uint(acc8[j]), __float_as_uint(acc8[j + 4]), false, false);
                            xp[32 * j] = x0[j] + g0[j] * (sw * __uint_as_float(p.x)); } }
                    __builtin_amdgcn_sched_barrier(0);
                }
            }
            GA_WAITV(0);
        }
        if (!(mode & 16)) ga_norm16<FINAL>(xout, H, ng, modsN, (size_t)tb + wave * 16, lane);
        __syncthreads();
    }
}

__device__ __forceinline__ void phase_conv(const bf16* BGU, const float* cw, bf16* Z, int G, int wg) {
    for (int item = wg * 512 + threadIdx.x; item < NTOK * 128; item += G * 512) {
        const int t = item >> 7, d0 = (item & 127) * 8, n = t & 2047;
        const bf16* row = BGU + (size_t)t * 2048 + d0;
        const u32x4 bg = *(const u32x4*)row;
        float y[8];
#pragma unroll
        for (int i = 0; i < 8; ++i) y[i] = 0.f;
#pragma unroll
        for (int dn = -1; dn <= 1; ++dn) {
            if (n + dn < 0 || n + dn >= 2048) continue;
            const u32x4 uu = *(const u32x4*)(row + (ptrdiff_t)dn * 2048 + 1024);
            const f32x4 w0 = *(const f32x4*)(cw + (dn + 1) * 1024 + d0), w1 = *(const f32x4*)(cw + (dn + 1) * 1024 + d0 + 4);
#pragma unroll
            for (int q = 0; q < 4; ++q) { const float wl = (q < 2) ? w0[2 * q] : w1[2 * q - 4], wh = (q < 2) ? w0[2 * q + 1] : w1[2 * q - 3];
                y[2 * q] += wl * bf_lo(uu[q]); y[2 * q + 1] += wh * bf_hi(uu[q]); }
        }
        u32x4 o;
#pragma unroll
        for (int q = 0; q < 4; ++q) o[q] = cvt_pk(bf_lo(bg[q]) * y[2 * q], bf_hi(bg[q]) * y[2 * q + 1]);
        *(u32x4*)(Z + (size_t)t * 1024 + d0) = o;
    }
}

__global__ void __launch_bounds__(NWAVES * 64, 2) fwd(Args args) {
    extern __shared__ __attribute__((aligned(16))) unsigned char lds_raw[];
    LAS unsigned char* lds = (LAS unsigned char*)lds_raw;
    const int tid = threadIdx.x, lane = tid & 63, wave = __builtin_amdgcn_readfirstlane(tid >> 6);
    const int G = gridDim.x, wg = blockIdx.x;
    const int gw = wg * NWAVES + wave, NGW = G * NWAVES;
    unsigned char* ws = args.ws;
    unsigned* ctl = (unsigned*)(ws + WS_CTL);
    for (int u = tid; u < (LDS_BYTES - LDSCTL_OFF) / 4; u += NWAVES * 64) ((LAS unsigned*)(lds + LDSCTL_OFF))[u] = 0u;
    __syncthreads();
    XcdBarrier bar; bar.bar = ctl + CW_BAR; bar.x = 0; bar.st = nullptr;
    if (N_LAUNCHES == 1) bar = xcd_barrier_post(ctl + CW_BAR, (volatile LAS unsigned*)(lds + MISC_OFF) + 8);
#define GRID_BAR() do { if (N_LAUNCHES == 1) xcd_barrier(bar); } while (0)
    const int lo = args.ph_lo, hi = args.ph_hi;
#ifndef PHASE_MASK
#define PHASE_MASK 0xffff
#endif
#define IN(k) (((PHASE_MASK >> (k)) & 1) && lo <= (k) && (k) < hi)
#define BOTH(k) (IN(k) && IN((k) + 1))
    const float* mods = (const float*)(ws + WS_MOD);
    float* xout = args.out;
    bf16* H = (bf16*)(ws + WS_H);

    if (IN(0)) { for (int rep = 0; rep < NREP(0); ++rep) { phase_prep(args, lds, G, wg, rep, 0); __syncthreads(); } if (BOTH(0)) GRID_BAR(); }
    if (IN(1)) { for (int rep = 0; rep < ((PROBE_PHASE == 1 && PROBE_SUB == 1) ? 2 : 1); ++rep) { phase_prep(args, lds, G, wg, 0, 1); __syncthreads(); }
                 for (int rep = 0; rep < ((PROBE_PHASE == 1 && PROBE_SUB == 0) ? 2 : 1); ++rep) phase_norm(args.in[0], args.in[2], args.in[6], mods, 0, H, nullptr, nullptr, nullptr, G, wg);
                 for (int rep = 0; rep < ((PROBE_PHASE == 1 && PROBE_SUB == 2) ? 2 : 1); ++rep) phase_wq8(args.in[16], (const float*)((const unsigned*)(ws + WS_CTL) + CW_COLMAX), ws + WS_WQ_T, lds, G, wg);
                 if (BOTH(1)) GRID_BAR(); }
    if (IN(2)) {
        for (int rep = 0; rep < NREP(2); ++rep) {
        { pg8::Gemm g{H, (const bf16*)(ws + WS_WIN_T), NTT, 1024, 1024}; pg8::StaticOrder S; S.init(NTT, 1024, G, wg);
          pg8::EpiBf16 E{(bf16*)(ws + WS_QK), 1024, 2, 0.125f};
          pg8::gemm_phase<pg8::EpiBf16, pg8::StaticOrder, true, true>(lds + RING_OFF, g, S, E); }
        { pg8::Gemm g{(const bf16*)(ws + WS_WIN_T) + (size_t)1024 * 1024, H, 1024, NTT, 1024}; pg8::StaticOrder S; S.init(1024, NTT, G, wg);
          pg8::EpiVF E{(bf16*)(ws + WS_VT), (bf16*)(ws + WS_VTC), (bf16*)(ws + WS_FT)};
          pg8::gemm_phase<pg8::EpiVF, pg8::StaticOrder, true, true>(lds + RING_OFF, g, S, E); }
        }
        if (BOTH(2)) GRID_BAR();
    }
    if (IN(3)) {
        { LAS float* rpl = (LAS float*)(lds + NWAVES * ATT_WAVE_LDS); for (int e = tid; e < 8 * 15 * 31; e += NWAVES * 64) rpl[e] = args.in[11][e]; __syncthreads();
          for (int rep = 0; rep < ((PROBE_PHASE == 3 && PROBE_SUB != 2) ? 2 : 1); ++rep)
          for (int u0 = wg; u0 < 1024; u0 += G) {
              int u = u0; if (G == 256) { const int xcd = wg & 7, idx = wg >> 3, round = u0 >> 8; u = ((xcd * 16 + round * 4 + (idx >> 3)) << 3) | (idx & 7); }
              const int b = u >> 6, h = (u >> 3) & 7, rq = u & 7;
              na_attn32_wave((const bf16*)(ws + WS_QK), (const bf16*)(ws + WS_VT), (const bf16*)(ws + WS_VTC), rpl + h * 465, lds + wave * ATT_WAVE_LDS, (bf16*)(ws + WS_A2), b, h, 4 * rq + 2 * (wave >> 2), wave & 3, lane);
          } }
        __syncthreads();
        for (int task = gw; task < 16 * 512; task += NGW) {
            const bf16* fp = (const bf16*)(ws + WS_FT) + (size_t)task * 2048 + lane * 32; float sacc = 0.f;
#pragma unroll
            for (int q = 0; q < 4; ++q) { const u32x4 v = *(const u32x4*)(fp + 8 * q);
#pragma unroll
                for (int z = 0; z < 4; ++z) sacc += bf_lo(v[z]) - bf_hi(v[z]); }
            sacc = wave_sum(sacc);
            if (lane == 0) { bf16* op = (bf16*)(ws + WS_A2) + ((size_t)(task >> 9) * 2048 + 1024) * 1536 + 512 + (task & 511); op[0] = (bf16)(cvt_pk(sacc, 0.f) & 0xffffu); op[512] = 0; }
        }
        { pg8::Gemm g{(const bf16*)(ws + WS_DFT), (const bf16*)(ws + WS_FT), 2048, 8192, 2048}; pg8::StaticOrder S; S.init(2048, 8192, G, wg);
          pg8::EpiDft E{(bf16*)(ws + WS_A2)};
          pg8::gemm_phase<pg8::EpiDft, pg8::StaticOrder, true, true>(lds + RING_OFF, g, S, E);
          if (PROBE_PHASE == 3 && PROBE_SUB != 1) pg8::gemm_phase<pg8::EpiDft, pg8::StaticOrder, true, true>(lds + RING_OFF, g, S, E); }
        if (BOTH(3)) GRID_BAR();
    }
    if (IN(4)) {
        pg8::Gemm g{(const bf16*)(ws + WS_A2), (const bf16*)(ws + WS_WOUT_T), NTOK, 1024, 1536}; pg8::StaticOrder S; S.init(NTOK, 1024, G, wg);
        pg8::EpiRes E{args.in[0], xout, mods + 2 * 1024, 6144, 1.f};
        pg8::gemm_phase<pg8::EpiRes, pg8::StaticOrder, true, true>(lds + RING_OFF, g, S, E); if (PROBE_PHASE == 4) pg8::gemm_phase<pg8::EpiRes, pg8::StaticOrder, true, true>(lds + RING_OFF, g, S, E);
        if (BOTH(4)) GRID_BAR();
    }
#define PEER_LAYER(L, pb) do { \
        const float* modsL = mods + (size_t)(L) * 17 * 6144; \
        if (IN(pb)) { for (int rep = 0; rep < NREP(pb); ++rep) phase_norm(xout, nullptr, args.in[7] + (L) * 1024, modsL, 3, nullptr, ws + WS_HQ, ws + WS_HQ8, (float*)(ws + WS_HS), G, wg); if (BOTH(pb)) GRID_BAR(); } \
        if (IN((pb) + 1)) { \
              \
            pg8::Gemm g{(const bf16*)(ws + WS_HQ8), (const bf16*)(ws + WS_WQ_T) + (size_t)(L) * 2048 * 512, NTOK, 2048, 512}; pg8::StaticOrder S; S.init(NTOK, 2048, G, wg); \
            pg8::EpiQ8 E{(bf16*)(ws + WS_PQ), (const float*)(ws + WS_HS), (const float*)((const unsigned*)(ws + WS_CTL) + CW_COLMAX) + (L) * 2048}; \
            pg8::gemm_phase<pg8::EpiQ8, pg8::StaticOrder, true, true>(lds + RING_OFF, g, S, E); if (PROBE_PHASE == (pb) + 1) pg8::gemm_phase<pg8::EpiQ8, pg8::StaticOrder, true, true>(lds + RING_OFF, g, S, E); \
            if (BOTH((pb) + 1)) GRID_BAR(); \
        } \
        if (IN((pb) + 2)) { \
            const bf16* KEYS = (const bf16*)(ws + WS_KEYS) + (size_t)(L) * 8 * 2 * 128 * 128; \
            for (int rep = 0; rep < NREP((pb) + 2); ++rep) phase_topk(lds, (const bf16*)(ws + WS_PQ), KEYS, (int*)(ws + WS_SELE), (float*)(ws + WS_SELG), args.in[18] + (size_t)(L) * 16384 * 1024, args.in[19] + (size_t)(L) * 16384 * 1024, ws + WS_TAB + (size_t)(2 * (L)) * 8 * MiB, (float*)(ws + WS_TSC) + (2 * (L)) * 16384, G, wg); \
            if (BOTH((pb) + 2)) GRID_BAR(); \
        } \
        if (IN((pb) + 3)) { \
            const unsigned char* down8 = ws + WS_TAB + (size_t)(2 * (L)) * 8 * MiB; const unsigned char* up8 = ws + WS_TAB + (size_t)(2 * (L) + 1) * 8 * MiB; \
            const float* sdn = (const float*)(ws + WS_TSC) + (2 * (L)) * 16384; const float* sup = sdn + 16384; \
            for (int grep_ = 0; grep_ < ((PROBE_PHASE == (pb) + 3 && PROBE_SUB >= 3) ? 3 : 1); ++grep_) { const int GMODE = (PROBE_PHASE != (pb) + 3 || PROBE_SUB < 3) ? 0 : (PROBE_SUB == 3) ? ((grep_ == 1) ? 2 : 0) : (PROBE_SUB == 4) ? (((grep_ == 1) ? 2 : 0) | (grep_ < 2 ? 16 : 0)) : (grep_ < 2 ? 12 : 0); \
            if ((L) == 0) phase_gather<false>(lds, H, ws + WS_HQ, (const float*)(ws + WS_HS), (const int*)(ws + WS_SELE), (const float*)(ws + WS_SELG), down8, up8, sdn, sup, modsL, xout, args.in[6] + 1024, mods + (size_t)17 * 6144, G, wg, GMODE); \
            else phase_gather<true>(lds, H, ws + WS_HQ, (const float*)(ws + WS_HS), (const int*)(ws + WS_SELE), (const float*)(ws + WS_SELG), down8, up8, sdn, sup, modsL, xout, args.in[8], nullptr, G, wg, GMODE); } \
            if (PROBE_PHASE == (pb) + 3 && PROBE_SUB < 3) phase_gather<true>(lds, H, ws + WS_HQ, (const float*)(ws + WS_HS), (const int*)(ws + WS_SELE), (const float*)(ws + WS_SELG), down8, up8, sdn, sup, modsL, xout, args.in[8], nullptr, G, wg, 17 | (PROBE_SUB == 1 ? 8 : PROBE_SUB == 2 ? 4 : 0)); \
            if (BOTH((pb) + 3)) GRID_BAR(); \
        } } while (0)

    PEER_LAYER(0, 5);
    if (IN(9)) {
        pg8::Gemm g{H, (const bf16*)(ws + WS_CVIN_T), NTOK, 3072, 1024}; pg8::StaticOrder S; S.init(NTOK, 3072, G, wg);
        pg8::EpiCv E{(bf16*)(ws + WS_BCV)};
        pg8::gemm_phase<pg8::EpiCv, pg8::StaticOrder, true, true>(lds + RING_OFF, g, S, E); if (PROBE_PHASE == 9) pg8::gemm_phase<pg8::EpiCv, pg8::StaticOrder, true, true>(lds + RING_OFF, g, S, E);
        if (BOTH(9)) GRID_BAR();
    }
    if (IN(10)) { for (int rep = 0; rep < NREP(10); ++rep) phase_conv((const bf16*)(ws + WS_BCV), args.in[14], H, G, wg); if (BOTH(10)) GRID_BAR(); }
    if (IN(11)) {
        pg8::Gemm g{H, (const bf16*)(ws + WS_CVOUT_T), NTOK, 1024, 1024}; pg8::StaticOrder S; S.init(NTOK, 1024, G, wg);
        pg8::EpiRes E{xout, xout, mods + (size_t)17 * 6144 + 2 * 1024, 6144, 1.f};
        pg8::gemm_phase<pg8::EpiRes, pg8::StaticOrder, true, true>(lds + RING_OFF, g, S, E);
        if (PROBE_PHASE == 11) { pg8::EpiRes E0{xout, xout, mods + (size_t)17 * 6144 + 2 * 1024, 6144, __int_as_float(args.pad)}; pg8::gemm_phase<pg8::EpiRes, pg8::StaticOrder, true, true>(lds + RING_OFF, g, S, E0); }
        if (BOTH(11)) GRID_BAR();
    }
    PEER_LAYER(1, 12);
#undef PEER_LAYER
#undef IN
#undef BOTH
#undef GRID_BAR
}

extern "C" void kernel_launch(void* const* d_in, const int* in_sizes, int n_in, void* d_out, int out_size, void* d_ws, size_t ws_size, hipStream_t stream) {
    static int grid = 0;
    if (grid == 0) {
        if (n_in != 20 || out_size != NTOK * D || ws_size < WS_END) { fprintf(stderr, "kernel_launch: unexpected shapes (n_in %d, out %d, ws %zu); nothing launched\n", n_in, out_size, ws_size); grid = -1; return; }
        int dev = 0, cus = 0;
        if (hipGetDevice(&dev) != hipSuccess || hipDeviceGetAttribute(&cus, hipDeviceAttributeMultiprocessorCount, dev) != hipSuccess) { grid = -1; return; }
        if (hipFuncSetAttribute((const void*)fwd, hipFuncAttributeMaxDynamicSharedMemorySize, LDS_BYTES) != hipSuccess) { fprintf(stderr, "kernel_launch: hipFuncSetAttribute failed\n"); grid = -1; return; }
        int per_cu = 0;
        if (hipOccupancyMaxActiveBlocksPerMultiprocessor(&per_cu, (const void*)fwd, NWAVES * 64, LDS_BYTES) != hipSuccess || per_cu < 1) fprintf(stderr, "kernel_launch: occupancy query reports %d\n", per_cu);
        (void)hipGetLastError();
        grid = cus;
    }
    if (grid < 0) return;
    (void)hipMemsetAsync((char*)d_ws + WS_CTL, 0, CTL_ZERO_BYTES, stream);
    Args a{};
    for (int i = 0; i < 20; ++i) a.in[i] = (const float*)d_in[i];
    a.out = (float*)d_out; a.ws = (unsigned char*)d_ws;
    for (int li = 0; li < N_LAUNCHES; ++li) {
        a.ph_lo = (N_LAUNCHES == 1) ? 0 : li; a.ph_hi = (N_LAUNCHES == 1) ? N_PHASES : li + 1; a.li = li;
        hipLaunchKernelGGL(fwd, dim3(grid), dim3(NWAVES * 64), LDS_BYTES, stream, a);
    }
}
```

Before: 2.149 ms.

## Store intermediate residual stream in bf16, merge QK and VF GEMMs, use DPP reductions

The residual stream between phases now lives in a bf16 buffer (XS) instead of fp32 xout. This halves the traffic of the residual epilogues and the norm reads. The Q/K and V/F projection GEMMs are merged into one phase through a dual tile scheduler, which removes a tail and allows a single pass. Wave reductions switch from shfl_xor to DPP/permlane swaps, the FNet DC-term loop is batched four tasks at a time, and some setup work is redistributed across workgroups. Rounding the intermediate residual to bf16 adds precision risk.

```diff
diff --git a/kernel.hip b/kernel.hip
--- a/kernel.hip
+++ b/kernel.hip
@@ -30,8 +30,8 @@
 __host__ __device__ __forceinline__ void stage_rc(int b, int& R, int& C) { const int st = b / 1024, sb = b % 1024, swz = sb ^ (((sb >> 9) & 1) << 5); R = (st >> 1) * 16 + swz / 64; C = (st & 1) * 32 + (swz % 64) / 2; }
 __host__ __device__ __forceinline__ int perm32(int rho) { const int n = rho >> 4, i = rho & 15; return 8 * (i >> 2) + 4 * n + (i & 3); }
 
-struct Unit { int pm, pn; };
-struct Gemm { const bf16_t* A; const bf16_t* Bt; int M, N, K; };
+struct Unit { int pm, pn; int which = 0; };
+struct Gemm { const bf16_t* A; const bf16_t* Bt; int M, N, K; const bf16_t* A2 = nullptr; const bf16_t* Bt2 = nullptr; };
 
 struct StaticOrder {
     int nM, nN, nwg, G, c;
@@ -46,7 +46,20 @@
     __device__ __forceinline__ void done(const Unit&) const {}
 };
 
-__device__ __forceinline__ unsigned cvt_pk_bf16(float lo, float hi) { unsigned r; asm volatile("v_cvt_pk_bf16_f32 %0, %1, %2" : "=v"(r) : "v"(lo), "v"(hi)); return r; }
+struct DualOrder {
+    StaticOrder s1, s2;
+    __host__ __device__ void init(int M1, int N1, int M2, int N2, int G_, int c_) { s1.init(M1, N1, G_, c_); s2.init(M2, N2, G_, c_); }
+    __host__ __device__ bool next(int i, Unit& u) const {
+        const long L = (long)i * s1.G + s1.c;
+        if (L < s1.nwg) { u.which = 0; return s1.next(i, u); }
+        const long L2 = L - s1.nwg; if (L2 >= s2.nwg) return false;
+        StaticOrder t = s2; t.c = (int)(L2 % s2.G); u.which = 1; return t.next((int)(L2 / s2.G), u);
+    }
+    __device__ __forceinline__ void a_ready(const Unit&) const {}
+    __device__ __forceinline__ void done(const Unit&) const {}
+};
+
+__device__ __forceinline__ unsigned cvt_pk_bf16(float lo, float hi) { unsigned r; asm("v_cvt_pk_bf16_f32 %0, %1, %2" : "=v"(r) : "v"(lo), "v"(hi)); return r; }
 
 
 struct EpiBf16 {
@@ -112,6 +125,11 @@
                     *(u32x4*)(rowp + bj * HALF) = w; } }
     }
 };
+struct EpiQKVF {
+    static constexpr bool PERM = true, AFTER_DRAIN = false;
+    EpiBf16 e1; EpiVF e2;
+    __device__ __forceinline__ void operator()(const f32x4 (&acc)[2][2][4][2], const Unit& u, int wr, int wc, int fr, int fq) const { if (u.which) e2(acc, u, wr, wc, fr, fq); else e1(acc, u, wr, wc, fr, fq); }
+};
 struct EpiDft {
     static constexpr bool PERM = true, AFTER_DRAIN = false;
     bf16_t* A2;
@@ -132,27 +150,39 @@
                         *(u32x4*)(mirp + bj * HALF) = x; } } }
     }
 };
-struct EpiRes {
-    static constexpr bool PERM = false, AFTER_DRAIN = false;
-    const float* base; float* out; const float* gate; int gpitch; float gsc;
+template <bool BASE_F32>
+struct EpiResB {
+    static constexpr bool PERM = true, AFTER_DRAIN = false;
+    const void* base; bf16_t* out; const float* gate; int gpitch; float gsc;
     __device__ __forceinline__ void operator()(const f32x4 (&acc)[2][2][4][2], const Unit& u, int wr, int wc, int fr, int fq) const {
-        const int row0 = u.pm * BM + wr * 64 + fr, col0 = u.pn * BM + wc * 32 + 4 * fq;
+        const int row0 = u.pm * BM + wr * 64 + fr, col0 = u.pn * BM + wc * 32 + 8 * fq;
         const float* gp = gate + (size_t)((u.pm * BM) >> 11) * gpitch + col0;
         f32x4 gv[2][2];
 #pragma unroll
         for (int bj = 0; bj < 2; ++bj)
 #pragma unroll
-            for (int n = 0; n < 2; ++n) gv[bj][n] = *(const f32x4*)(gp + bj * HALF + n * 16);
-#pragma unroll
-        for (int ai = 0; ai < 2; ++ai)
+            for (int n = 0; n < 2; ++n) gv[bj][n] = *(const f32x4*)(gp + bj * HALF + n * 4) * gsc;
+#pragma unroll
+        for (int ai = 0; ai < 2; ++ai) {
+            f32x4 bq[4][2][2]; u32x4 bw[4][2];
 #pragma unroll
             for (int m = 0; m < 4; ++m) { const size_t off = (size_t)(row0 + ai * HALF + m * 16) * 1024 + col0;
 #pragma unroll
-                for (int bj = 0; bj < 2; ++bj)
-#pragma unroll
-                    for (int n = 0; n < 2; ++n) { const f32x4 bs = *(const f32x4*)(base + off + bj * HALF + n * 16);
-                        *(f32x4*)(out + off + bj * HALF + n * 16) = bs + gv[bj][n] * acc[ai][bj][m][n] * gsc; }
-                asm volatile("" ::: "memory"); }
+                for (int bj = 0; bj < 2; ++bj) {
+                    if (BASE_F32) { bq[m][bj][0] = *(const f32x4*)((const float*)base + off + bj * HALF); bq[m][bj][1] = *(const f32x4*)((const float*)base + off + bj * HALF + 4); }
+                    else bw[m][bj] = *(const u32x4*)((const bf16_t*)base + off + bj * HALF); } }
+#pragma unroll
+            for (int m = 0; m < 4; ++m) { const size_t off = (size_t)(row0 + ai * HALF + m * 16) * 1024 + col0;
+#pragma unroll
+                for (int bj = 0; bj < 2; ++bj) { f32x4 b0, b1;
+                    if (BASE_F32) { b0 = bq[m][bj][0]; b1 = bq[m][bj][1]; }
+                    else { const u32x4 w = bw[m][bj];
+                        b0 = (f32x4){__uint_as_float(w.x << 16), __uint_as_float(w.x & 0xffff0000u), __uint_as_float(w.y << 16), __uint_as_float(w.y & 0xffff0000u)};
+                        b1 = (f32x4){__uint_as_float(w.z << 16), __uint_as_float(w.z & 0xffff0000u), __uint_as_float(w.w << 16), __uint_as_float(w.w & 0xffff0000u)}; }
+                    const f32x4 v0 = b0 + gv[bj][0] * acc[ai][bj][m][0], v1 = b1 + gv[bj][1] * acc[ai][bj][m][1];
+                    u32x4 o; o.x = cvt_pk_bf16(v0[0], v0[1]); o.y = cvt_pk_bf16(v0[2], v0[3]); o.z = cvt_pk_bf16(v1[0], v1[1]); o.w = cvt_pk_bf16(v1[2], v1[3]);
+                    *(u32x4*)(out + off + bj * HALF) = o; } }
+        }
     }
 };
 
@@ -167,10 +197,16 @@
         for (int bj = 0; bj < 2; ++bj)
 #pragma unroll
             for (int n = 0; n < 2; ++n) cs[bj][n] = *(const f32x4*)(wsc + col0 + bj * HALF + n * 4) * (1.0f / 127.0f);
+        float rsv[2][4];
 #pragma unroll
         for (int ai = 0; ai < 2; ++ai)
 #pragma unroll
-            for (int m = 0; m < 4; ++m) { const int row = row0 + ai * HALF + m * 16; const float rs = hs[2 * (size_t)row];
+            for (int m = 0; m < 4; ++m) rsv[ai][m] = hs[2 * (size_t)(row0 + ai * HALF + m * 16)];
+        asm volatile("" : "+v"(rsv[0][0]), "+v"(rsv[0][1]), "+v"(rsv[0][2]), "+v"(rsv[0][3]), "+v"(rsv[1][0]), "+v"(rsv[1][1]), "+v"(rsv[1][2]), "+v"(rsv[1][3]));
+#pragma unroll
+        for (int ai = 0; ai < 2; ++ai)
+#pragma unroll
+            for (int m = 0; m < 4; ++m) { const int row = row0 + ai * HALF + m * 16; const float rs = rsv[ai][m];
                 bf16_t* rowp = O + (size_t)row * 2048 + col0;
 #pragma unroll
                 for (int bj = 0; bj < 2; ++bj) { const i32x4_t a0 = __builtin_bit_cast(i32x4_t, acc[ai][bj][m][0]), a1 = __builtin_bit_cast(i32x4_t, acc[ai][bj][m][1]);
@@ -222,7 +258,7 @@
 #pragma unroll
                 for (int n = 0; n < 2; ++n) acc[a][b][m][n] = (f32x4){0.f, 0.f, 0.f, 0.f};
     bf16x8 At[4][2], B0[2][2], B1[2][2];
-    const char* cA = (const char*)g.A + (size_t)cur.pm * tstep; const char* cB = (const char*)g.Bt + (size_t)cur.pn * tstep;
+    const char* cA = (const char*)(cur.which ? g.A2 : g.A) + (size_t)cur.pm * tstep; const char* cB = (const char*)(cur.which ? g.Bt2 : g.Bt) + (size_t)cur.pn * tstep;
     S.a_ready(cur);
     if constexpr (SP2) {
         PG8_STAGE(PG8_SB(0, 0), cB, voffB); PG8_STAGE(PG8_SB(0, 1), cB + hstep, voffB); PG8_STAGE(PG8_SA(0, 0), cA, voffA); PG8_STAGE(PG8_SA(0, 1), cA + hstep, voffA);
@@ -239,7 +275,7 @@
     }
     for (;;) {
         const bool has_next = S.next(ui + 1, nxt);
-        const char* nA = has_next ? (const char*)g.A + (size_t)nxt.pm * tstep : cA; const char* nB = has_next ? (const char*)g.Bt + (size_t)nxt.pn * tstep : cB;
+        const char* nA = has_next ? (const char*)(nxt.which ? g.A2 : g.A) + (size_t)nxt.pm * tstep : cA; const char* nB = has_next ? (const char*)(nxt.which ? g.Bt2 : g.Bt) + (size_t)nxt.pn * tstep : cB;
         for (int t = 0; t < nt; t += 2) {
             const bool last = (t == nt - 2);
             const char* a1 = cA + (size_t)(t + 1) * kstep;
@@ -321,9 +357,10 @@
 constexpr size_t WS_KEYS = 25 * MiB;
 constexpr size_t WS_DFT = 28 * MiB;
 constexpr size_t WS_TAB = 48 * MiB;
-constexpr size_t WS_TSC = 96 * MiB;
-constexpr size_t WS_HQ = 112 * MiB;
-constexpr size_t WS_HS = 144 * MiB;
+constexpr size_t WS_TSC = 44 * MiB;
+constexpr size_t WS_HQ = 80 * MiB;
+constexpr size_t WS_HS = 45 * MiB;
+constexpr size_t WS_XS = 112 * MiB;
 constexpr size_t WS_H = 176 * MiB;
 constexpr size_t WS_R = 248 * MiB;
 constexpr size_t WS_QK = WS_R;
@@ -413,16 +450,28 @@
     __syncthreads();
 }
 
+template <int CTRL> __device__ __forceinline__ float dpp_mov(float v) { return __uint_as_float((unsigned)__builtin_amdgcn_update_dpp(0, (int)__float_as_uint(v), CTRL, 0xf, 0xf, true)); }
+__device__ __forceinline__ float xor16_of(float v) { const u32x2 p = __builtin_amdgcn_permlane16_swap(__float_as_uint(v), __float_as_uint(v), false, false);
+    return __uint_as_float(((threadIdx.x >> 4) & 1) ? p.x : p.y); }
+__device__ __forceinline__ float xor32_of(float v) { const u32x2 p = __builtin_amdgcn_permlane32_swap(__float_as_uint(v), __float_as_uint(v), false, false);
+    return __uint_as_float(((threadIdx.x >> 5) & 1) ? p.x : p.y); }
 __device__ __forceinline__ float wave_sum(float v) {
-#pragma unroll
-    for (int o = 1; o < 64; o <<= 1) v += __shfl_xor(v, o);
+    v += dpp_mov<0xB1>(v); v += dpp_mov<0x4E>(v); v += dpp_mov<0x141>(v); v += dpp_mov<0x140>(v);
+    { const u32x2 p = __builtin_amdgcn_permlane16_swap(__float_as_uint(v), __float_as_uint(v), false, false); v = __uint_as_float(p.x) + __uint_as_float(p.y); }
+    { const u32x2 p = __builtin_amdgcn_permlane32_swap(__float_as_uint(v), __float_as_uint(v), false, false); v = __uint_as_float(p.x) + __uint_as_float(p.y); }
+    return v;
+}
+__device__ __forceinline__ float wave_max(float v) {
+    v = fmaxf(v, dpp_mov<0xB1>(v)); v = fmaxf(v, dpp_mov<0x4E>(v)); v = fmaxf(v, dpp_mov<0x141>(v)); v = fmaxf(v, dpp_mov<0x140>(v));
+    { const u32x2 p = __builtin_amdgcn_permlane16_swap(__float_as_uint(v), __float_as_uint(v), false, false); v = fmaxf(__uint_as_float(p.x), __uint_as_float(p.y)); }
+    { const u32x2 p = __builtin_amdgcn_permlane32_swap(__float_as_uint(v), __float_as_uint(v), false, false); v = fmaxf(__uint_as_float(p.x), __uint_as_float(p.y)); }
     return v;
 }
 
 __device__ __forceinline__ void p0_transpose_item(const float* W, int N, bf16* WT, int ldt, LAS float* scr, int item, int lane, bool cvmap = false) {
     const int nblk = N / 32, kb = item / nblk, nb = item % nblk, k0 = 64 * kb, n0 = 32 * nb;
     int n0m = n0; if (cvmap && n0 >= 1024) { const int isv = n0 >= 2048, d = n0 - (isv ? 2048 : 1024); n0m = 1024 + 256 * (d >> 7) + 128 * isv + (d & 127); }
-#pragma unroll 8
+#pragma unroll 32
     for (int i = 0; i < 32; ++i) { const int kk = 2 * i + (lane >> 5); scr[kk * 33 + (lane & 31)] = W[(size_t)(k0 + kk) * N + n0 + (lane & 31)]; }
     LDS_WAIT(); asm volatile("" ::: "memory");
     const int c = lane & 7;
@@ -465,7 +514,7 @@
 #pragma unroll
     for (int r = 0; r < 17; ++r)
 #pragma unroll
-        for (int j = 0; j < 4; ++j) { float v = acc[r][j]; v += __shfl_xor(v, 16); v += __shfl_xor(v, 32); acc[r][j] = v; }
+        for (int j = 0; j < 4; ++j) { float v = acc[r][j]; v += xor16_of(v); v += xor32_of(v); acc[r][j] = v; }
     if (kq == 0) {
 #pragma unroll
         for (int r = 0; r < 17; ++r) *(LAS f32x4*)(red + (w * 17 + r) * 64 + cg * 4) = acc[r];
@@ -522,7 +571,10 @@
     const int tid = threadIdx.x, lane = tid & 63, wave = __builtin_amdgcn_readfirstlane(tid >> 6);
     unsigned char* ws = a.ws;
     if (PSUB(1) && part == 0) for (int u = wg; u < 192; u += G) adaln_item(a.in[1], a.in[3], a.in[4], a.in[5], (float*)(ws + WS_MOD), (LAS float*)lds, u);
-    if (PSUB(1) && part == 0) for (int u = G - 1 - wg; u < 128; u += G) wprime_item(a.in[12], a.in[10], (bf16*)(ws + WS_WOUT_T), (LAS float*)lds, u);
+    if (PSUB(1) && part == 0) {
+        if (G >= 256) { const int nfree = G - 192; if (wg >= 192) for (int u = wg - 192; u < 128; u += nfree) wprime_item(a.in[12], a.in[10], (bf16*)(ws + WS_WOUT_T), (LAS float*)lds, u); }
+        else for (int u = G - 1 - wg; u < 128; u += G) wprime_item(a.in[12], a.in[10], (bf16*)(ws + WS_WOUT_T), (LAS float*)lds, u);
+    }
     if (PSUB(2)) {
         LAS float* scr = (LAS float*)(lds + wave * 16384);
         const int gw = ((wg + G / 2) % G) * NWAVES + wave, NGW = G * NWAVES;
@@ -538,9 +590,9 @@
             {
               const int L = r >= I_WQ ? 1 : 0, it2 = r - L * I_WQ, kb = it2 / 64, nb = it2 % 64;
               const float* wp = a.in[16] + ((size_t)L * 1024 + kb * 64 + (lane >> 5) * 32) * 2048 + nb * 32 + (lane & 31); float am = 0.f;
-#pragma unroll 8
+#pragma unroll 32
               for (int k = 0; k < 32; ++k) am = fmaxf(am, fabsf(wp[(size_t)k * 2048]));
-              am = fmaxf(am, __shfl_xor(am, 32));
+              am = fmaxf(am, xor32_of(am));
               if (lane < 32) atomicMax((unsigned*)(ws + WS_CTL) + CW_COLMAX + L * 2048 + nb * 32 + lane, __float_as_uint(am)); }
         }
     }
@@ -567,12 +619,15 @@
 #undef PSUB
 }
 
-__device__ __forceinline__ void norm_rows4(const float* xrow, const float* g, const float* sh, const float* sc, bf16* orow, unsigned char* hq, unsigned char* hq8, float* hs, int lane) {
+template <bool XBF>
+__device__ __forceinline__ void norm_rows4(const void* xrow, const float* g, const float* sh, const float* sc, bf16* orow, unsigned char* hq, unsigned char* hq8, float* hs, int lane) {
     f32x4 v[4][4];
 #pragma unroll
     for (int q = 0; q < 4; ++q)
 #pragma unroll
-        for (int j = 0; j < 4; ++j) v[q][j] = ((const f32x4*)(xrow + q * 1024))[lane + 64 * j];
+        for (int j = 0; j < 4; ++j) {
+            if (XBF) { const u32x2 w = ((const u32x2*)((const bf16*)xrow + q * 1024))[lane + 64 * j]; v[q][j] = (f32x4){bf_lo(w.x), bf_hi(w.x), bf_lo(w.y), bf_hi(w.y)}; }
+            else v[q][j] = ((const f32x4*)((const float*)xrow + q * 1024))[lane + 64 * j]; }
     f32x4 gsc[4], gsh[4];
 #pragma unroll
     for (int j = 0; j < 4; ++j) { const f32x4 gg = ((const f32x4*)g)[lane + 64 * j], a = ((const f32x4*)sh)[lane + 64 * j], b = ((const f32x4*)sc)[lane + 64 * j]; gsc[j] = gg * (b + 1.0f); gsh[j] = a; }
@@ -582,9 +637,7 @@
 #pragma unroll
         for (int j = 0; j < 4; ++j) s[q] += (v[q][j].x * v[q][j].x + v[q][j].y * v[q][j].y) + (v[q][j].z * v[q][j].z + v[q][j].w * v[q][j].w); }
 #pragma unroll
-    for (int o = 1; o < 64; o <<= 1)
-#pragma unroll
-        for (int q = 0; q < 4; ++q) s[q] += __shfl_xor(s[q], o);
+    for (int q = 0; q < 4; ++q) s[q] = wave_sum(s[q]);
     float am[4];
 #pragma unroll
     for (int q = 0; q < 4; ++q) { const float r = 1.0f / sqrtf(s[q] * (1.f / 1024.f) + 1e-6f); am[q] = 0.f;
@@ -594,9 +647,7 @@
             if (orow) { u32x2 w; w.x = cvt_pk(y.x, y.y); w.y = cvt_pk(y.z, y.w); ((u32x2*)(orow + q * 1024))[lane + 64 * j] = w; } } }
     if (hq) {
 #pragma unroll
-        for (int o = 1; o < 64; o <<= 1)
-#pragma unroll
-            for (int q = 0; q < 4; ++q) am[q] = fmaxf(am[q], __shfl_xor(am[q], o));
+        for (int q = 0; q < 4; ++q) am[q] = wave_max(am[q]);
         float qs[4];
 #pragma unroll
         for (int q = 0; q < 4; ++q) { const float inv = am[q] > 0.f ? 119.0f / am[q] : 0.f; qs[q] = 0.f;
@@ -608,30 +659,29 @@
                     whi |= ((unsigned)hi & 15u) << (4 * z); wlo |= ((unsigned)lo & 15u) << (4 * z); w8 |= ((unsigned)q8 & 255u) << (8 * z); }
                 ((unsigned short*)hqr)[lane + 64 * j] = (unsigned short)whi; ((unsigned short*)(hqr + 512))[lane + 64 * j] = (unsigned short)wlo; ((unsigned*)h8r)[lane + 64 * j] = w8; } }
 #pragma unroll
-        for (int o = 1; o < 64; o <<= 1)
-#pragma unroll
-            for (int q = 0; q < 4; ++q) qs[q] += __shfl_xor(qs[q], o);
+        for (int q = 0; q < 4; ++q) qs[q] = wave_sum(qs[q]);
         if (lane == 0) {
 #pragma unroll
             for (int q = 0; q < 4; ++q) { hs[2 * q] = am[q] * (1.0f / 119.0f); hs[2 * q + 1] = qs[q]; } }
     }
 }
-__device__ __forceinline__ void phase_norm(const float* xsrc, const float* ctx, const float* gvec, const float* modsL, int c0, bf16* H, unsigned char* HQ, unsigned char* HQ8, float* HS, int G, int wg) {
+template <bool XBF>
+__device__ __forceinline__ void phase_norm(const void* xsrc, const float* ctx, const float* gvec, const float* modsL, int c0, bf16* H, unsigned char* HQ, unsigned char* HQ8, float* HS, int G, int wg) {
     const int lane = threadIdx.x & 63, wave = __builtin_amdgcn_readfirstlane(threadIdx.x >> 6);
     const int gw = wg * NWAVES + wave, NGW = G * NWAVES;
     const int nrows = ctx ? NTT : NTOK;
 #pragma unroll 1
     for (int m = 4 * gw; m < nrows; m += 4 * NGW) {
-        const float* xr; int mr;
-        if (m < NTOK) { xr = xsrc + (size_t)m * D; mr = m >> 11; } else { xr = ctx + (size_t)(m - NTOK) * D; mr = 16; }
+        const void* xr; int mr;
+        if (m < NTOK) { xr = XBF ? (const void*)((const bf16*)xsrc + (size_t)m * D) : (const void*)((const float*)xsrc + (size_t)m * D); mr = m >> 11; } else { xr = ctx + (size_t)(m - NTOK) * D; mr = 16; }
         const float* mp = modsL + (size_t)mr * 6144 + c0 * 1024;
-        norm_rows4(xr, gvec, mp, mp + 1024, H ? H + (size_t)m * D : nullptr, HQ ? HQ + (size_t)m * 1024 : nullptr, HQ8 + (size_t)m * 1024, HS + 2 * (size_t)m, lane);
+        norm_rows4<XBF>(xr, gvec, mp, mp + 1024, H ? H + (size_t)m * D : nullptr, HQ ? HQ + (size_t)m * 1024 : nullptr, HQ8 + (size_t)m * 1024, HS + 2 * (size_t)m, lane);
     }
 }
 
 __device__ __forceinline__ void wq8_transpose_item(const float* W, const float* colmax, unsigned char* WT8, LAS float* scr, int item, int lane) {
     const int kb = item / 64, nb = item % 64, k0 = 64 * kb, n0 = 32 * nb;
-#pragma unroll 8
+#pragma unroll 32
     for (int i = 0; i < 32; ++i) { const int kk = 2 * i + (lane >> 5); scr[kk * 33 + (lane & 31)] = W[(size_t)(k0 + kk) * 2048 + n0 + (lane & 31)]; }
     LDS_WAIT(); asm volatile("" ::: "memory");
     const int c = lane & 7;
@@ -708,15 +758,19 @@
             const int kr = sr0 + t;
             const bool rok = (kr >= srq) && (kr < srq + 8);
             const LAS float* rrow = rpl + min(max(kr - qrow + 7, 0), 14) * 31;
+            float bias[16];
+#pragma unroll
+            for (int v = 0; v < 16; ++v) { const int kc = c32 + 8 * (v >> 2) + 4 * hi + (v & 3); bias[v] = rrow[min(max(kc - cq + 15, 0), 30)]; }
+            asm volatile("" : "+v"(bias[0]), "+v"(bias[1]), "+v"(bias[2]), "+v"(bias[3]), "+v"(bias[4]), "+v"(bias[5]), "+v"(bias[6]), "+v"(bias[7]));
+            asm volatile("" : "+v"(bias[8]), "+v"(bias[9]), "+v"(bias[10]), "+v"(bias[11]), "+v"(bias[12]), "+v"(bias[13]), "+v"(bias[14]), "+v"(bias[15]));
 #pragma unroll
             for (int v = 0; v < 16; ++v) { const int kc = c32 + 8 * (v >> 2) + 4 * hi + (v & 3); const bool ok = rok && (kc >= cs) && (kc < cs + 16);
-                const float bias = rrow[min(max(kc - cq + 15, 0), 30)];
-                sv[v] = ok ? sv[v] + bias : -INFINITY; }
+                sv[v] = ok ? sv[v] + bias[v] : -INFINITY; }
         }
         float mx = sv[0];
 #pragma unroll
         for (int v = 1; v < 16; ++v) mx = fmaxf(mx, sv[v]);
-        mx = fmaxf(mx, __shfl_xor(mx, 32));
+        mx = fmaxf(mx, xor32_of(mx));
         const float m_new = fmaxf(m_run, mx);
         const float alpha = __expf(m_run - m_new);
         float ps = 0.f;
@@ -739,7 +793,7 @@
             }
         }
     }
-    l_run += __shfl_xor(l_run, 32);
+    l_run += xor32_of(l_run);
     const float inv = 1.0f / l_run;
     bf16* orow = A2 + tq * 1536 + h * 64 + 4 * hi;
 #pragma unroll
@@ -752,15 +806,19 @@
 __device__ __forceinline__ int f2key(float f) { const int b = (int)__float_as_uint(f); return b ^ ((b >> 31) & 0x7fffffff); }
 __device__ __forceinline__ float key2f(int k) { return __uint_as_float((unsigned)(k ^ ((k >> 31) & 0x7fffffff))); }
 __device__ __forceinline__ void ce_desc(int& a, int& b) { const int t = max(a, b); b = min(a, b); a = t; }
-template <int N> __device__ __forceinline__ void bitonic_sort_desc(int (&v)[N]) {
-#pragma unroll
-    for (int k = 2; k <= N; k <<= 1) {
-#pragma unroll
-        for (int j = k >> 1; j > 0; j >>= 1) {
-#pragma unroll
-            for (int i = 0; i < N; ++i) { const int l = i ^ j; if (l > i) { if ((i & k) == 0) ce_desc(v[i], v[l]); else ce_desc(v[l], v[i]); } }
-        }
-    }
+__device__ __forceinline__ void sort16_desc(int (&v)[16]) {
+#define CE(a, b) ce_desc(v[a], v[b])
+    CE(0, 13); CE(1, 12); CE(2, 15); CE(3, 14); CE(4, 8); CE(5, 6); CE(7, 11); CE(9, 10);
+    CE(0, 5); CE(1, 7); CE(2, 9); CE(3, 4); CE(6, 13); CE(8, 14); CE(10, 15); CE(11, 12);
+    CE(0, 1); CE(2, 3); CE(4, 5); CE(6, 8); CE(7, 9); CE(10, 11); CE(12, 13); CE(14, 15);
+    CE(0, 2); CE(1, 3); CE(4, 10); CE(5, 11); CE(6, 7); CE(8, 9); CE(12, 14); CE(13, 15);
+    CE(1, 2); CE(3, 12); CE(4, 6); CE(5, 7); CE(8, 10); CE(9, 11); CE(13, 14);
+    CE(1, 4); CE(2, 6); CE(5, 8); CE(7, 10); CE(9, 13); CE(11, 14);
+    CE(2, 4); CE(3, 6); CE(9, 12); CE(11, 13);
+    CE(3, 5); CE(6, 8); CE(7, 9); CE(10, 12);
+    CE(3, 4); CE(5, 6); CE(7, 8); CE(9, 10); CE(11, 12);
+    CE(6, 7); CE(8, 9);
+#undef CE
 }
 template <int N> __device__ __forceinline__ void bitonic_merge_desc(int (&v)[N]) {
 #pragma unroll
@@ -768,6 +826,14 @@
 #pragma unroll
         for (int i = 0; i < N; ++i) { const int l = i ^ j; if (l > i) ce_desc(v[i], v[l]); }
     }
+}
+template <int X> __device__ __forceinline__ void topk_cross_max(int (&v)[16]) {
+#pragma unroll
+    for (int i = 0; i < 8; ++i) { const int j = 15 - i;
+        u32x2 s1, s2;
+        if (X == 16) { s1 = __builtin_amdgcn_permlane16_swap((unsigned)v[i], (unsigned)v[j], false, false); s2 = __builtin_amdgcn_permlane16_swap((unsigned)v[j], (unsigned)v[i], false, false); }
+        else { s1 = __builtin_amdgcn_permlane32_swap((unsigned)v[i], (unsigned)v[j], false, false); s2 = __builtin_amdgcn_permlane32_swap((unsigned)v[j], (unsigned)v[i], false, false); }
+        v[i] = max((int)s1.x, (int)s2.y); v[j] = max((int)s2.x, (int)s1.y); }
 }
 constexpr int TOPK_LDS_PER_WAVE = 16 * 52 * 4;
 constexpr int TOPK_KROW = 136;
@@ -787,18 +853,12 @@
             for (int j = 0; j < 4; ++j) { const int n = 16 * t + 4 * fq + j; const int key = (f2key(av[j]) & ~127) | n;
                 if (t < 4) lo[4 * t + j] = key; else hi[4 * (t - 4) + j] = key; }
         }
-        bitonic_sort_desc<16>(lo); bitonic_sort_desc<16>(hi);
+        sort16_desc(lo); sort16_desc(hi);
 #pragma unroll
         for (int i = 0; i < 16; ++i) lo[i] = max(lo[i], hi[15 - i]);
         bitonic_merge_desc<16>(lo);
-#pragma unroll
-        for (int x = 16; x <= 32; x <<= 1) {
-#pragma unroll
-            for (int i = 0; i < 16; ++i) hi[i] = __shfl_xor(lo[15 - i], x);
-#pragma unroll
-            for (int i = 0; i < 16; ++i) lo[i] = max(lo[i], hi[i]);
-            bitonic_merge_desc<16>(lo);
-        }
+        topk_cross_max<16>(lo); bitonic_merge_desc<16>(lo);
+        topk_cross_max<32>(lo); bitonic_merge_desc<16>(lo);
 #pragma unroll
         for (int i = 0; i < 16; ++i) top[p][i] = lo[i];
     }
@@ -820,16 +880,9 @@
             tb[pad ? 51 : gbase + sl] = (ka & 127) * 128 + (kb & 127);
         }
     }
-    bitonic_sort_desc<16>(g0);
-#pragma unroll
-    for (int x = 16; x <= 32; x <<= 1) {
-        int hi2[16];
-#pragma unroll
-        for (int i = 0; i < 16; ++i) hi2[i] = __shfl_xor(g0[15 - i], x);
-#pragma unroll
-        for (int i = 0; i < 16; ++i) g0[i] = max(g0[i], hi2[i]);
-        bitonic_merge_desc<16>(g0);
-    }
+    sort16_desc(g0);
+    topk_cross_max<16>(g0); bitonic_merge_desc<16>(g0);
+    topk_cross_max<32>(g0); bitonic_merge_desc<16>(g0);
     int kmax = g0[0];
 #pragma unroll
     for (int i = 1; i < 16; ++i) kmax = max(kmax, g0[i]);
@@ -879,7 +932,7 @@
                 float ss = 0.f, am = 0.f; \
                 _Pragma("unroll") for (int q = 0; q < 4; ++q) { ss += (X[q][0] * X[q][0] + X[q][1] * X[q][1]) + (X[q][2] * X[q][2] + X[q][3] * X[q][3]); \
                     am = fmaxf(am, fmaxf(fmaxf(fabsf(X[q][0]), fabsf(X[q][1])), fmaxf(fabsf(X[q][2]), fabsf(X[q][3])))); } \
-                ss = wave_sum(ss); _Pragma("unroll") for (int o = 1; o < 64; o <<= 1) am = fmaxf(am, __shfl_xor(am, o)); \
+                ss = wave_sum(ss); am = wave_max(am); \
                 scv = fmaxf(0.35f * sqrtf(ss * (1.0f / 1024.0f)), am * (1.0f / 16.0f)); const float inv = scv > 0.f ? 1.0f / scv : 0.f; \
                 unsigned w0 = 0u, w1 = 0u; \
                 _Pragma("unroll") for (int q = 0; q < 4; ++q) _Pragma("unroll") for (int z = 0; z < 4; ++z) { \
@@ -889,7 +942,7 @@
             } else {               \
                 float am = 0.f; \
                 _Pragma("unroll") for (int q = 0; q < 4; ++q) am = fmaxf(am, fmaxf(fmaxf(fabsf(X[q][0]), fabsf(X[q][1])), fmaxf(fabsf(X[q][2]), fabsf(X[q][3])))); \
-                _Pragma("unroll") for (int o = 1; o < 64; o <<= 1) am = fmaxf(am, __shfl_xor(am, o)); \
+                am = wave_max(am); \
                 const float inv = am > 0.f ? 6.0f / am : 0.f; unsigned p0 = 0u, p1 = 0u; \
                 p0 = __builtin_amdgcn_cvt_scalef32_pk_fp4_f32(p0, X[0][0] * inv, X[0][1] * inv, 1.0f, 0); p0 = __builtin_amdgcn_cvt_scalef32_pk_fp4_f32(p0, X[0][2] * inv, X[0][3] * inv, 1.0f, 1); \
                 p0 = __builtin_amdgcn_cvt_scalef32_pk_fp4_f32(p0, X[1][0] * inv, X[1][1] * inv, 1.0f, 2); p0 = __builtin_amdgcn_cvt_scalef32_pk_fp4_f32(p0, X[1][2] * inv, X[1][3] * inv, 1.0f, 3); \
@@ -940,6 +993,8 @@
 constexpr int GA_SE_OFF = 0, GA_AW_OFF = 32768;
 constexpr int GA_IMG_OFF = 0, GA_IMG_WAVE = 16384;
 constexpr int GA_WA_OFF = 131072 + 1024, GA_WS_OFF = GA_WA_OFF + 24576;
+constexpr int GA_GATE_OFF = GA_WS_OFF + 512;
+static_assert(GA_GATE_OFF + 4096 <= LDS_BYTES, "gather LDS map");
 static_assert(GA_IMG_OFF + 8 * GA_IMG_WAVE <= LDSCTL_OFF && GA_WS_OFF + 512 <= LDS_BYTES, "gather LDS map");
 typedef __amdgpu_buffer_rsrc_t brsrc_t;
 __device__ __forceinline__ brsrc_t ga_rsrc(const unsigned char* tab) { return __builtin_amdgcn_make_buffer_rsrc((void*)tab, 0, 8 << 20, 0x00020000); }
@@ -970,7 +1025,7 @@
         for (int i = 0; i < 8; ++i) awp[8 * i] = o[i] + d[i]; }
 }
 template <bool FINAL>
-__device__ __forceinline__ void ga_norm16(float* xout, bf16* H, const float* ng, const float* modsN, const size_t t0, const int lane) {
+__device__ __forceinline__ void ga_norm16(const bf16* xs, float* fout, bf16* H, const float* ng, const float* modsN, const size_t t0, const int lane) {
     f32x4 gsc[4], gsh[4];
 #pragma unroll
     for (int j = 0; j < 4; ++j) { const f32x4 gg = ((const f32x4*)ng)[lane + 64 * j];
@@ -982,29 +1037,33 @@
 #pragma unroll
         for (int q = 0; q < 4; ++q)
 #pragma unroll
-            for (int j = 0; j < 4; ++j) xv[q][j] = ((const f32x4*)(xout + (t0 + tg + q) * 1024))[lane + 64 * j];
+            for (int j = 0; j < 4; ++j) { const u32x2 w = ((const u32x2*)(xs + (t0 + tg + q) * 1024))[lane + 64 * j]; xv[q][j] = (f32x4){bf_lo(w.x), bf_hi(w.x), bf_lo(w.y), bf_hi(w.y)}; }
         float ss[4];
 #pragma unroll
         for (int q = 0; q < 4; ++q) { ss[q] = 0.f;
 #pragma unroll
             for (int j = 0; j < 4; ++j) ss[q] += (xv[q][j].x * xv[q][j].x + xv[q][j].y * xv[q][j].y) + (xv[q][j].z * xv[q][j].z + xv[q][j].w * xv[q][j].w); }
 #pragma unroll
-        for (int o = 1; o < 64; o <<= 1)
-#pragma unroll
-            for (int q = 0; q < 4; ++q) ss[q] += __shfl_xor(ss[q], o);
+        for (int q = 0; q < 4; ++q) ss[q] = wave_sum(ss[q]);
 #pragma unroll
         for (int q = 0; q < 4; ++q) { const float rn = 1.0f / sqrtf(ss[q] * (1.f / 1024.f) + 1e-6f); const size_t t = t0 + tg + q;
             if (FINAL) {
 #pragma unroll
-                for (int j = 0; j < 4; ++j) ((f32x4*)(xout + t * 1024))[lane + 64 * j] = xv[q][j] * rn * gsc[j];
+                for (int j = 0; j < 4; ++j) ((f32x4*)(fout + t * 1024))[lane + 64 * j] = xv[q][j] * rn * gsc[j];
             } else { u32x2* o8 = (u32x2*)(H + t * 1024) + lane;
 #pragma unroll
                 for (int j = 0; j < 4; ++j) { const f32x4 y = (xv[q][j] * rn) * gsc[j] + gsh[j]; u32x2 w; w.x = cvt_pk(y.x, y.y); w.y = cvt_pk(y.z, y.w); o8[64 * j] = w; } } }
     }
+}
+__device__ __forceinline__ float erf_as(float x) {
+    const float ax = fabsf(x), t = 1.0f / __builtin_fmaf(0.3275911f, ax, 1.0f);
+    float p = __builtin_fmaf(1.061405429f, t, -1.453152027f); p = __builtin_fmaf(p, t, 1.421413741f); p = __builtin_fmaf(p, t, -0.284496736f); p = __builtin_fmaf(p, t, 0.254829592f);
+    const float y = 1.0f - p * t * __expf(-ax * ax);
+    return copysignf(y, x);
 }
 template <bool FINAL>
 __device__ __forceinline__ void phase_gather(LAS unsigned char* lds, bf16* H, const unsigned char* HQ, const float* HS, const int* sel_e, const float* sel_g, const unsigned char* down4, const unsigned char* up4, const float* sdown, const float* sup,
-                                             const float* modsL, float* xout, const float* ng, const float* modsN, int G, int wg, int mode) {
+                                             const float* modsL, bf16* xs, float* fout, const float* ng, const float* modsN, int G, int wg, int mode) {
     const bool dummy = (mode & 1) != 0;
     const int tid = threadIdx.x, lane = tid & 63, wave = __builtin_amdgcn_readfirstlane(tid >> 6);
     const int r = lane >> 3, c = lane & 7;
@@ -1013,9 +1072,14 @@
 #pragma unroll 1
     for (int blk = wg; blk < NTOK / 128; blk += G) {
         const int tb = blk * 128;
-        for (int i = tid; i < 128 * 128 / 4; i += 512) { typedef int i32x4 __attribute__((ext_vector_type(4))); const i32x4 e = ((const i32x4*)(sel_e + (size_t)tb * 128))[i];
-            u32x2 w; w.x = (unsigned)e.x | ((unsigned)e.y << 16); w.y = (unsigned)e.z | ((unsigned)e.w << 16); ((LAS u32x2*)SE)[i] = w;
-            ((LAS f32x4*)AW)[i] = (f32x4){0.f, 0.f, 0.f, 0.f}; }
+        { typedef int i32x4 __attribute__((ext_vector_type(4))); i32x4 ev[8];
+#pragma unroll
+            for (int k = 0; k < 8; ++k) ev[k] = ((const i32x4*)(sel_e + (size_t)tb * 128))[tid + 512 * k];
+            asm volatile("" : "+v"(ev[0]), "+v"(ev[1]), "+v"(ev[2]), "+v"(ev[3]), "+v"(ev[4]), "+v"(ev[5]), "+v"(ev[6]), "+v"(ev[7]));
+#pragma unroll
+            for (int k = 0; k < 8; ++k) { const int i = tid + 512 * k; const i32x4 e = ev[k];
+                u32x2 w; w.x = (unsigned)e.x | ((unsigned)e.y << 16); w.y = (unsigned)e.z | ((unsigned)e.w << 16); ((LAS u32x2*)SE)[i] = w;
+                ((LAS f32x4*)AW)[i] = (f32x4){0.f, 0.f, 0.f, 0.f}; } }
         __syncthreads();
         const LAS unsigned short* sew = SE + wave * 2048 + r;
         LAS float* aww = AW + wave * 2048 + r;
@@ -1043,17 +1107,54 @@
             }
         }
         float wr[32];
-#pragma unroll 16
-        for (int j = 0; j < 32; ++j) { const int idx = wave * 2048 + j * 64 + lane; const unsigned e = SE[idx]; const float* hsp = HS + 2 * ((size_t)tb + (idx >> 7)); const float x = (AW[idx] + 0.5f * hsp[1]) * (sdown[e] * hsp[0]);
-            const float g = sel_g[(size_t)tb * 128 + idx]; wr[j] = dummy ? 0.f : ((mode & 2) ? -g : g) * 0.5f * x * (1.0f + erff(x * 0.70710678118654752f)) * sup[e]; }
+        {
+            LAS float* SC = (LAS float*)(lds + GA_AW_OFF);
+            unsigned ev2[16];
+#pragma unroll
+            for (int j = 0; j < 32; ++j) { const int idx = wave * 2048 + j * 64 + lane; const unsigned e = SE[idx]; const float* hsp = HS + 2 * ((size_t)tb + (idx >> 7));
+                wr[j] = __builtin_fmaf(0.5f, hsp[1], AW[idx]) * hsp[0]; if (j & 1) ev2[j >> 1] |= e << 16; else ev2[j >> 1] = e; }
+            __builtin_amdgcn_sched_barrier(0);
+            f32x4 st[8];
+#pragma unroll
+            for (int k = 0; k < 8; ++k) st[k] = ((const f32x4*)sdown)[tid + 512 * k];
+            __syncthreads();
+#pragma unroll
+            for (int k = 0; k < 8; ++k) ((LAS f32x4*)SC)[tid + 512 * k] = st[k];
+            __syncthreads();
+            __builtin_amdgcn_sched_barrier(0);
+            float gq[32];
+#pragma unroll
+            for (int k = 0; k < 8; ++k) st[k] = ((const f32x4*)sup)[tid + 512 * k];
+#pragma unroll
+            for (int j = 0; j < 32; ++j) gq[j] = sel_g[(size_t)tb * 128 + wave * 2048 + j * 64 + lane];
+            __builtin_amdgcn_sched_barrier(0);
+#pragma unroll
+            for (int j = 0; j < 32; ++j) { const unsigned e = (j & 1) ? (ev2[j >> 1] >> 16) : (ev2[j >> 1] & 0xffffu); const float x = wr[j] * SC[e];
+                wr[j] = 0.5f * x * (1.0f + erf_as(x * 0.70710678118654752f)); }
+#pragma unroll
+            for (int j = 0; j < 32; j += 8)
+                asm volatile("" : "+v"(wr[j]), "+v"(wr[j + 1]), "+v"(wr[j + 2]), "+v"(wr[j + 3]), "+v"(wr[j + 4]), "+v"(wr[j + 5]), "+v"(wr[j + 6]), "+v"(wr[j + 7]));
+            __builtin_amdgcn_sched_barrier(0);
+            __syncthreads();
+#pragma unroll
+            for (int k = 0; k < 8; ++k) ((LAS f32x4*)SC)[tid + 512 * k] = st[k];
+            if (tid < 256) ((LAS f32x4*)(lds + GA_GATE_OFF))[tid] = ((const f32x4*)(modsL + (size_t)(tb >> 11) * 6144 + 5 * 1024))[tid];
+            __syncthreads();
+            __builtin_amdgcn_sched_barrier(0);
+#pragma unroll
+            for (int j = 0; j < 32; ++j) { const int idx = wave * 2048 + j * 64 + lane; const unsigned e = (j & 1) ? (ev2[j >> 1] >> 16) : (ev2[j >> 1] & 0xffffu);
+                const float g = gq[j]; wr[j] = dummy ? 0.f : wr[j] * (((mode & 2) ? -g : g) * SC[e]); }
+#pragma unroll
+            for (int j = 0; j < 32; j += 8)
+                asm volatile("" : "+v"(wr[j]), "+v"(wr[j + 1]), "+v"(wr[j + 2]), "+v"(wr[j + 3]), "+v"(wr[j + 4]), "+v"(wr[j + 5]), "+v"(wr[j + 6]), "+v"(wr[j + 7]));
+        }
         __syncthreads();
         {
             LAS unsigned char* WA = lds + GA_WA_OFF + wave * 3072; LAS float* WS = (LAS float*)(lds + GA_WS_OFF) + wave * 16;
 #pragma unroll
             for (int tk = 0; tk < 16; ++tk) {
                 float m = fmaxf(fabsf(wr[2 * tk]), fabsf(wr[2 * tk + 1]));
-#pragma unroll
-                for (int o = 1; o < 64; o <<= 1) m = fmaxf(m, __shfl_xor(m, o));
+                m = wave_max(m);
                 const float inv = m > 0.f ? 6.0f / m : 0.f;
                 if (lane == 0) WS[tk] = m * (1.0f / 6.0f);
 #pragma unroll
@@ -1094,14 +1195,18 @@
 #pragma unroll 1
             for (int it = 0; it < 64; ++it) {
                 const size_t t = (size_t)tb + wave * 16 + (it & 15); const int col = (it >> 4) * 256 + 128 * (lane >> 5) + (lane & 31);
-                float* xp = xout + t * 1024 + col;
+                bf16* xp = xs + t * 1024 + col;
 #pragma unroll
                 for (int hf = 0; hf < 2; ++hf) {
-                    if (hf == 0) { if (it == 0) GA_WAITV(8); else GA_WAITV(12); } else GA_WAITV(8);
+                    GA_WAITV(8);
                     __builtin_amdgcn_sched_barrier(0);
                     typedef int i32x2_t __attribute__((ext_vector_type(2)));
                     i32x2_t b0[8], b1[8]; u32x4 wa;
                     { const unsigned a = waa + (unsigned)((it & 15) * 192 + hf * 96); asm volatile("ds_read_b128 %0, %1" : "=v"(wa) : "v"(a) : "memory"); }
+                    if (hf == 0) {
+                        const unsigned ga = (unsigned)(__UINTPTR_TYPE__)(lds + GA_GATE_OFF) + 4u * (unsigned)col;
+                        asm volatile("ds_read_b32 %0, %4\n\tds_read_b32 %1, %4 offset:128\n\tds_read_b32 %2, %4 offset:256\n\tds_read_b32 %3, %4 offset:384"
+                                     : "=v"(g0[0]), "=v"(g0[1]), "=v"(g0[2]), "=v"(g0[3]) : "v"(ga) : "memory"); }
 #pragma unroll
                     for (int cb = 0; cb < 8; ++cb) { const unsigned a = (rda ^ (unsigned)(16 * cb)) + (unsigned)(hf * 8192);
                         asm volatile("ds_read_b64_tr_b4 %0, %1" : "=v"(b0[cb]) : "v"(a) : "memory");
@@ -1109,11 +1214,12 @@
                     asm volatile("s_waitcnt lgkmcnt(0)" : "+v"(b0[0]), "+v"(b0[1]), "+v"(b0[2]), "+v"(b0[3]), "+v"(b0[4]), "+v"(b0[5]), "+v"(b0[6]), "+v"(b0[7]) :: "memory");
                     asm volatile("" : "+v"(b1[0]), "+v"(b1[1]), "+v"(b1[2]), "+v"(b1[3]), "+v"(b1[4]), "+v"(b1[5]), "+v"(b1[6]), "+v"(b1[7]) :: "memory");
                     asm volatile("" : "+v"(wa) :: "memory");
+                    if (hf == 0) asm volatile("" : "+v"(g0[0]), "+v"(g0[1]), "+v"(g0[2]), "+v"(g0[3]) :: "memory");
                     __builtin_amdgcn_sched_barrier(0);
                     const int itn = (it + 1) & 63; const unsigned son = ((unsigned)(itn >> 4) << 21) + ce16;
-                    if (hf == 0) { const float* gp = modsL + (size_t)(t >> 11) * 6144 + 5 * 1024 + col;
-#pragma unroll
-                        for (int j = 0; j < 4; ++j) { x0[j] = xp[32 * j]; g0[j] = gp[32 * j]; }
+                    if (hf == 0) {
+#pragma unroll
+                        for (int j = 0; j < 4; ++j) x0[j] = __uint_as_float((unsigned)xp[32 * j] << 16);
                         seB = *(const u32x4*)(setr + (size_t)(itn & 15) * 256 + 128);
                         __builtin_amdgcn_sched_barrier(0);
                         GA_DMA8(seA, 0, son);
@@ -1138,38 +1244,56 @@
                     if (hf == 1) { const float sw = __builtin_bit_cast(float, __builtin_amdgcn_readlane(__builtin_bit_cast(int, wsv), it & 15));
 #pragma unroll
                         for (int j = 0; j < 4; ++j) { const u32x2 p = __builtin_amdgcn_permlane32_swap(__float_as_uint(acc8[j]), __float_as_uint(acc8[j + 4]), false, false);
-                            xp[32 * j] = x0[j] + g0[j] * (sw * __uint_as_float(p.x)); } }
+                            xp[32 * j] = (bf16)(cvt_pk(x0[j] + g0[j] * (sw * __uint_as_float(p.x)), 0.f) & 0xffffu); } }
                     __builtin_amdgcn_sched_barrier(0);
                 }
             }
             GA_WAITV(0);
         }
-        if (!(mode & 16)) ga_norm16<FINAL>(xout, H, ng, modsN, (size_t)tb + wave * 16, lane);
+        if (!(mode & 16)) ga_norm16<FINAL>(xs, fout, H, ng, modsN, (size_t)tb + wave * 16, lane);
         __syncthreads();
     }
 }
 
 __device__ __forceinline__ void phase_conv(const bf16* BGU, const float* cw, bf16* Z, int G, int wg) {
-    for (int item = wg * 512 + threadIdx.x; item < NTOK * 128; item += G * 512) {
-        const int t = item >> 7, d0 = (item & 127) * 8, n = t & 2047;
-        const bf16* row = BGU + (size_t)t * 2048 + d0;
-        const u32x4 bg = *(const u32x4*)row;
-        float y[8];
-#pragma unroll
-        for (int i = 0; i < 8; ++i) y[i] = 0.f;
-#pragma unroll
-        for (int dn = -1; dn <= 1; ++dn) {
-            if (n + dn < 0 || n + dn >= 2048) continue;
-            const u32x4 uu = *(const u32x4*)(row + (ptrdiff_t)dn * 2048 + 1024);
-            const f32x4 w0 = *(const f32x4*)(cw + (dn + 1) * 1024 + d0), w1 = *(const f32x4*)(cw + (dn + 1) * 1024 + d0 + 4);
-#pragma unroll
-            for (int q = 0; q < 4; ++q) { const float wl = (q < 2) ? w0[2 * q] : w1[2 * q - 4], wh = (q < 2) ? w0[2 * q + 1] : w1[2 * q - 3];
-                y[2 * q] += wl * bf_lo(uu[q]); y[2 * q + 1] += wh * bf_hi(uu[q]); }
-        }
-        u32x4 o;
-#pragma unroll
-        for (int q = 0; q < 4; ++q) o[q] = cvt_pk(bf_lo(bg[q]) * y[2 * q], bf_hi(bg[q]) * y[2 * q + 1]);
-        *(u32x4*)(Z + (size_t)t * 1024 + d0) = o;
+    constexpr int R = 32;
+#pragma unroll 1
+    for (int cgi = wg * 512 + threadIdx.x; cgi < (NTOK / R) * 128; cgi += G * 512) {
+        const int d0 = (cgi & 127) * 8, t0 = (cgi >> 7) * R, n0 = t0 & 2047;
+        float w[3][8];
+#pragma unroll
+        for (int k = 0; k < 3; ++k) { const f32x4 w0 = *(const f32x4*)(cw + k * 1024 + d0), w1 = *(const f32x4*)(cw + k * 1024 + d0 + 4);
+#pragma unroll
+            for (int z = 0; z < 4; ++z) { w[k][z] = w0[z]; w[k][4 + z] = w1[z]; } }
+        const bf16* bb = BGU + (size_t)t0 * 2048 + d0; const bf16* ub = bb + 1024;
+        bf16* zp = Z + (size_t)t0 * 1024 + d0;
+        const u32x4 zero = (u32x4){0u, 0u, 0u, 0u};
+        u32x4 up = n0 == 0 ? zero : *(const u32x4*)(ub - 2048), uc = *(const u32x4*)ub;
+        u32x4 un[4], bgn[4];
+#pragma unroll
+        for (int k = 0; k < 4; ++k) { un[k] = *(const u32x4*)(ub + (size_t)(k + 1) * 2048); bgn[k] = *(const u32x4*)(bb + (size_t)k * 2048); }
+#pragma unroll 1
+        for (int g = 0; g < R / 4; ++g) {
+            u32x4 u1[4], bg[4];
+#pragma unroll
+            for (int k = 0; k < 4; ++k) { u1[k] = un[k]; bg[k] = bgn[k]; }
+            if (g + 1 < R / 4) {
+#pragma unroll
+                for (int k = 0; k < 4; ++k) { const int tk = 4 * (g + 1) + k;
+                    un[k] = (n0 + tk + 1 < 2048) ? *(const u32x4*)(ub + (size_t)(tk + 1) * 2048) : zero; bgn[k] = *(const u32x4*)(bb + (size_t)tk * 2048); }
+            }
+#pragma unroll
+            for (int k = 0; k < 4; ++k) {
+                u32x4 o;
+#pragma unroll
+                for (int q = 0; q < 4; ++q) {
+                    const float yl = w[0][2 * q] * bf_lo(up[q]) + w[1][2 * q] * bf_lo(uc[q]) + w[2][2 * q] * bf_lo(u1[k][q]);
+                    const float yh = w[0][2 * q + 1] * bf_hi(up[q]) + w[1][2 * q + 1] * bf_hi(uc[q]) + w[2][2 * q + 1] * bf_hi(u1[k][q]);
+                    o[q] = cvt_pk(bf_lo(bg[k][q]) * yl, bf_hi(bg[k][q]) * yh); }
+                *(u32x4*)(zp + (size_t)(4 * g + k) * 1024) = o;
+                up = uc; uc = u1[k];
+            }
+        }
     }
 }
 
@@ -1193,22 +1317,19 @@
 #define IN(k) (((PHASE_MASK >> (k)) & 1) && lo <= (k) && (k) < hi)
 #define BOTH(k) (IN(k) && IN((k) + 1))
     const float* mods = (const float*)(ws + WS_MOD);
-    float* xout = args.out;
+    float* xout = args.out; bf16* XS = (bf16*)(ws + WS_XS);
     bf16* H = (bf16*)(ws + WS_H);
 
     if (IN(0)) { for (int rep = 0; rep < NREP(0); ++rep) { phase_prep(args, lds, G, wg, rep, 0); __syncthreads(); } if (BOTH(0)) GRID_BAR(); }
     if (IN(1)) { for (int rep = 0; rep < ((PROBE_PHASE == 1 && PROBE_SUB == 1) ? 2 : 1); ++rep) { phase_prep(args, lds, G, wg, 0, 1); __syncthreads(); }
-                 for (int rep = 0; rep < ((PROBE_PHASE == 1 && PROBE_SUB == 0) ? 2 : 1); ++rep) phase_norm(args.in[0], args.in[2], args.in[6], mods, 0, H, nullptr, nullptr, nullptr, G, wg);
+                 for (int rep = 0; rep < ((PROBE_PHASE == 1 && PROBE_SUB == 0) ? 2 : 1); ++rep) phase_norm<false>(args.in[0], args.in[2], args.in[6], mods, 0, H, nullptr, nullptr, nullptr, G, wg);
                  for (int rep = 0; rep < ((PROBE_PHASE == 1 && PROBE_SUB == 2) ? 2 : 1); ++rep) phase_wq8(args.in[16], (const float*)((const unsigned*)(ws + WS_CTL) + CW_COLMAX), ws + WS_WQ_T, lds, G, wg);
                  if (BOTH(1)) GRID_BAR(); }
     if (IN(2)) {
         for (int rep = 0; rep < NREP(2); ++rep) {
-        { pg8::Gemm g{H, (const bf16*)(ws + WS_WIN_T), NTT, 1024, 1024}; pg8::StaticOrder S; S.init(NTT, 1024, G, wg);
-          pg8::EpiBf16 E{(bf16*)(ws + WS_QK), 1024, 2, 0.125f};
-          pg8::gemm_phase<pg8::EpiBf16, pg8::StaticOrder, true, true>(lds + RING_OFF, g, S, E); }
-        { pg8::Gemm g{(const bf16*)(ws + WS_WIN_T) + (size_t)1024 * 1024, H, 1024, NTT, 1024}; pg8::StaticOrder S; S.init(1024, NTT, G, wg);
-          pg8::EpiVF E{(bf16*)(ws + WS_VT), (bf16*)(ws + WS_VTC), (bf16*)(ws + WS_FT)};
-          pg8::gemm_phase<pg8::EpiVF, pg8::StaticOrder, true, true>(lds + RING_OFF, g, S, E); }
+        { pg8::Gemm g{H, (const bf16*)(ws + WS_WIN_T), NTT, 1024, 1024, (const bf16*)(ws + WS_WIN_T) + (size_t)1024 * 1024, H}; pg8::DualOrder S; S.init(NTT, 1024, 1024, NTT, G, wg);
+          pg8::EpiQKVF E{pg8::EpiBf16{(bf16*)(ws + WS_QK), 1024, 2, 0.125f}, pg8::EpiVF{(bf16*)(ws + WS_VT), (bf16*)(ws + WS_VTC), (bf16*)(ws + WS_FT)}};
+          pg8::gemm_phase<pg8::EpiQKVF, pg8::DualOrder, true, true>(lds + RING_OFF, g, S, E); }
         }
         if (BOTH(2)) GRID_BAR();
     }
@@ -1221,14 +1342,24 @@
               na_attn32_wave((const bf16*)(ws + WS_QK), (const bf16*)(ws + WS_VT), (const bf16*)(ws + WS_VTC), rpl + h * 465, lds + wave * ATT_WAVE_LDS, (bf16*)(ws + WS_A2), b, h, 4 * rq + 2 * (wave >> 2), wave & 3, lane);
           } }
         __syncthreads();
-        for (int task = gw; task < 16 * 512; task += NGW) {
-            const bf16* fp = (const bf16*)(ws + WS_FT) + (size_t)task * 2048 + lane * 32; float sacc = 0.f;
-#pragma unroll
-            for (int q = 0; q < 4; ++q) { const u32x4 v = *(const u32x4*)(fp + 8 * q);
-#pragma unroll
-                for (int z = 0; z < 4; ++z) sacc += bf_lo(v[z]) - bf_hi(v[z]); }
-            sacc = wave_sum(sacc);
-            if (lane == 0) { bf16* op = (bf16*)(ws + WS_A2) + ((size_t)(task >> 9) * 2048 + 1024) * 1536 + 512 + (task & 511); op[0] = (bf16)(cvt_pk(sacc, 0.f) & 0xffffu); op[512] = 0; }
+        for (int task0 = gw; task0 < 16 * 512; task0 += 4 * NGW) {
+            u32x4 fv[4][4];
+#pragma unroll
+            for (int i = 0; i < 4; ++i) { const int task = min(task0 + i * NGW, 16 * 512 - 1); const bf16* fp = (const bf16*)(ws + WS_FT) + (size_t)task * 2048 + lane * 32;
+#pragma unroll
+                for (int q = 0; q < 4; ++q) fv[i][q] = *(const u32x4*)(fp + 8 * q); }
+            float sacc[4];
+#pragma unroll
+            for (int i = 0; i < 4; ++i) { sacc[i] = 0.f;
+#pragma unroll
+                for (int q = 0; q < 4; ++q)
+#pragma unroll
+                    for (int z = 0; z < 4; ++z) sacc[i] += bf_lo(fv[i][q][z]) - bf_hi(fv[i][q][z]); }
+#pragma unroll
+            for (int i = 0; i < 4; ++i) sacc[i] = wave_sum(sacc[i]);
+#pragma unroll
+            for (int i = 0; i < 4; ++i) { const int task = task0 + i * NGW;
+                if (lane == 0 && task < 16 * 512) { bf16* op = (bf16*)(ws + WS_A2) + ((size_t)(task >> 9) * 2048 + 1024) * 1536 + 512 + (task & 511); op[0] = (bf16)(cvt_pk(sacc[i], 0.f) & 0xffffu); op[512] = 0; } }
         }
         { pg8::Gemm g{(const bf16*)(ws + WS_DFT), (const bf16*)(ws + WS_FT), 2048, 8192, 2048}; pg8::StaticOrder S; S.init(2048, 8192, G, wg);
           pg8::EpiDft E{(bf16*)(ws + WS_A2)};
@@ -1238,13 +1369,13 @@
     }
     if (IN(4)) {
         pg8::Gemm g{(const bf16*)(ws + WS_A2), (const bf16*)(ws + WS_WOUT_T), NTOK, 1024, 1536}; pg8::StaticOrder S; S.init(NTOK, 1024, G, wg);
-        pg8::EpiRes E{args.in[0], xout, mods + 2 * 1024, 6144, 1.f};
-        pg8::gemm_phase<pg8::EpiRes, pg8::StaticOrder, true, true>(lds + RING_OFF, g, S, E); if (PROBE_PHASE == 4) pg8::gemm_phase<pg8::EpiRes, pg8::StaticOrder, true, true>(lds + RING_OFF, g, S, E);
+        pg8::EpiResB<true> E{args.in[0], XS, mods + 2 * 1024, 6144, 1.f};
+        pg8::gemm_phase<pg8::EpiResB<true>, pg8::StaticOrder, true, true>(lds + RING_OFF, g, S, E); if (PROBE_PHASE == 4) pg8::gemm_phase<pg8::EpiResB<true>, pg8::StaticOrder, true, true>(lds + RING_OFF, g, S, E);
         if (BOTH(4)) GRID_BAR();
     }
 #define PEER_LAYER(L, pb) do { \
         const float* modsL = mods + (size_t)(L) * 17 * 6144; \
-        if (IN(pb)) { for (int rep = 0; rep < NREP(pb); ++rep) phase_norm(xout, nullptr, args.in[7] + (L) * 1024, modsL, 3, nullptr, ws + WS_HQ, ws + WS_HQ8, (float*)(ws + WS_HS), G, wg); if (BOTH(pb)) GRID_BAR(); } \
+        if (IN(pb)) { for (int rep = 0; rep < NREP(pb); ++rep) phase_norm<true>(XS, nullptr, args.in[7] + (L) * 1024, modsL, 3, nullptr, ws + WS_HQ, ws + WS_HQ8, (float*)(ws + WS_HS), G, wg); if (BOTH(pb)) GRID_BAR(); } \
         if (IN((pb) + 1)) { \
               \
             pg8::Gemm g{(const bf16*)(ws + WS_HQ8), (const bf16*)(ws + WS_WQ_T) + (size_t)(L) * 2048 * 512, NTOK, 2048, 512}; pg8::StaticOrder S; S.init(NTOK, 2048, G, wg); \
@@ -1261,9 +1392,9 @@
             const unsigned char* down8 = ws + WS_TAB + (size_t)(2 * (L)) * 8 * MiB; const unsigned char* up8 = ws + WS_TAB + (size_t)(2 * (L) + 1) * 8 * MiB; \
             const float* sdn = (const float*)(ws + WS_TSC) + (2 * (L)) * 16384; const float* sup = sdn + 16384; \
             for (int grep_ = 0; grep_ < ((PROBE_PHASE == (pb) + 3 && PROBE_SUB >= 3) ? 3 : 1); ++grep_) { const int GMODE = (PROBE_PHASE != (pb) + 3 || PROBE_SUB < 3) ? 0 : (PROBE_SUB == 3) ? ((grep_ == 1) ? 2 : 0) : (PROBE_SUB == 4) ? (((grep_ == 1) ? 2 : 0) | (grep_ < 2 ? 16 : 0)) : (grep_ < 2 ? 12 : 0); \
-            if ((L) == 0) phase_gather<false>(lds, H, ws + WS_HQ, (const float*)(ws + WS_HS), (const int*)(ws + WS_SELE), (const float*)(ws + WS_SELG), down8, up8, sdn, sup, modsL, xout, args.in[6] + 1024, mods + (size_t)17 * 6144, G, wg, GMODE); \
-            else phase_gather<true>(lds, H, ws + WS_HQ, (const float*)(ws + WS_HS), (const int*)(ws + WS_SELE), (const float*)(ws + WS_SELG), down8, up8, sdn, sup, modsL, xout, args.in[8], nullptr, G, wg, GMODE); } \
-            if (PROBE_PHASE == (pb) + 3 && PROBE_SUB < 3) phase_gather<true>(lds, H, ws + WS_HQ, (const float*)(ws + WS_HS), (const int*)(ws + WS_SELE), (const float*)(ws + WS_SELG), down8, up8, sdn, sup, modsL, xout, args.in[8], nullptr, G, wg, 17 | (PROBE_SUB == 1 ? 8 : PROBE_SUB == 2 ? 4 : 0)); \
+            if ((L) == 0) phase_gather<false>(lds, H, ws + WS_HQ, (const float*)(ws + WS_HS), (const int*)(ws + WS_SELE), (const float*)(ws + WS_SELG), down8, up8, sdn, sup, modsL, XS, xout, args.in[6] + 1024, mods + (size_t)17 * 6144, G, wg, GMODE); \
+            else phase_gather<true>(lds, H, ws + WS_HQ, (const float*)(ws + WS_HS), (const int*)(ws + WS_SELE), (const float*)(ws + WS_SELG), down8, up8, sdn, sup, modsL, XS, xout, args.in[8], nullptr, G, wg, GMODE); } \
+            if (PROBE_PHASE == (pb) + 3 && PROBE_SUB < 3) phase_gather<true>(lds, H, ws + WS_HQ, (const float*)(ws + WS_HS), (const int*)(ws + WS_SELE), (const float*)(ws + WS_SELG), down8, up8, sdn, sup, modsL, XS, xout, args.in[8], nullptr, G, wg, 17 | (PROBE_SUB == 1 ? 8 : PROBE_SUB == 2 ? 4 : 0)); \
             if (BOTH((pb) + 3)) GRID_BAR(); \
         } } while (0)
 
@@ -1277,9 +1408,9 @@
     if (IN(10)) { for (int rep = 0; rep < NREP(10); ++rep) phase_conv((const bf16*)(ws + WS_BCV), args.in[14], H, G, wg); if (BOTH(10)) GRID_BAR(); }
     if (IN(11)) {
         pg8::Gemm g{H, (const bf16*)(ws + WS_CVOUT_T), NTOK, 1024, 1024}; pg8::StaticOrder S; S.init(NTOK, 1024, G, wg);
-        pg8::EpiRes E{xout, xout, mods + (size_t)17 * 6144 + 2 * 1024, 6144, 1.f};
-        pg8::gemm_phase<pg8::EpiRes, pg8::StaticOrder, true, true>(lds + RING_OFF, g, S, E);
-        if (PROBE_PHASE == 11) { pg8::EpiRes E0{xout, xout, mods + (size_t)17 * 6144 + 2 * 1024, 6144, __int_as_float(args.pad)}; pg8::gemm_phase<pg8::EpiRes, pg8::StaticOrder, true, true>(lds + RING_OFF, g, S, E0); }
+        pg8::EpiResB<false> E{XS, XS, mods + (size_t)17 * 6144 + 2 * 1024, 6144, 1.f};
+        pg8::gemm_phase<pg8::EpiResB<false>, pg8::StaticOrder, true, true>(lds + RING_OFF, g, S, E);
+        if (PROBE_PHASE == 11) { pg8::EpiResB<false> E0{XS, XS, mods + (size_t)17 * 6144 + 2 * 1024, 6144, __int_as_float(args.pad)}; pg8::gemm_phase<pg8::EpiResB<false>, pg8::StaticOrder, true, true>(lds + RING_OFF, g, S, E0); }
         if (BOTH(11)) GRID_BAR();
     }
     PEER_LAYER(1, 12);
```

Result: faster. 1.910 ms (-11.1%).
